# Kernel optimization log

Hardware: AMD Instinct MI355X
Metric: run time of the kernel (lower is better)

The kernel has to match this reference:

```python
"""One inference step of a 4-layer hybrid streaming encoder trunk (chunk-causal, CHUNK = 64).

Layer i uses token mixer (i mod 2): even layers = chunked band attention with a learned,
clipped relative-position bias (own chunk + 8 previous chunks); odd layers = Mamba-2 SSD
(grouped B/C, depthwise causal conv on x/B/C, chunked scan, SiLU gate, grouped RMSNorm).
Every layer is followed by a dense squared-ReLU MLP. Post-norm DeepNorm residuals:
x <- LayerNorm(ALPHA * x + sublayer(x)).

Inputs
  x_prompt    (BATCH, SEQ, D_MODEL)           first SEQ frames of new streams, positions 0..SEQ-1
  x_sample    (DEC_BATCH, DEC_SEQ, D_MODEL)   next frames of running streams, positions PAST_LEN..
  cache_k, cache_v (N_ATT_LAYERS, DEC_BATCH, min(WIN, PAST_LEN), N_HEADS, HEAD_DIM)
              newest K/V rows of the past still inside the 8-chunk left band
  state_ssm   (N_SSM_LAYERS, DEC_BATCH, SSM_HEADS, SSM_HEAD_DIM, D_STATE)  SSD recurrent state
  state_conv  (N_SSM_LAYERS, DEC_BATCH, CONV_WIDTH - 1, CONV_CH)          last x/B/C conv inputs
  then the weights (stacked per mixer type / per layer).

Output tuple
  y_prompt      (BATCH, SEQ, D_MODEL)
  y_sample      (DEC_BATCH, DEC_SEQ, D_MODEL)
  k_prompt      (N_ATT_LAYERS, BATCH, min(WIN, SEQ), N_HEADS, HEAD_DIM)   band K rows left by the prompt
  v_prompt      (N_ATT_LAYERS, BATCH, min(WIN, SEQ), N_HEADS, HEAD_DIM)
  ssm_prompt    (N_SSM_LAYERS, BATCH, SSM_HEADS, SSM_HEAD_DIM, D_STATE)
  conv_prompt   (N_SSM_LAYERS, BATCH, CONV_WIDTH - 1, CONV_CH)
  k_sample      (N_ATT_LAYERS, DEC_BATCH, DEC_SEQ, N_HEADS, HEAD_DIM)     new K rows of the sample frames
  v_sample      (N_ATT_LAYERS, DEC_BATCH, DEC_SEQ, N_HEADS, HEAD_DIM)
  ssm_sample    (N_SSM_LAYERS, DEC_BATCH, SSM_HEADS, SSM_HEAD_DIM, D_STATE)
  conv_sample   (N_SSM_LAYERS, DEC_BATCH, CONV_WIDTH - 1, CONV_CH)
"""
import math
import jax, jax.numpy as jnp
from jax import lax

D_MODEL = 1024
BATCH = 32
SEQ = 2048
DEPTH = 4
DEC_BATCH = 32
DEC_SEQ = 64
PAST_LEN = 4096

CHUNK = 64
N_LEFT_CHUNKS = 8
WIN = N_LEFT_CHUNKS * CHUNK
BAND = WIN + CHUNK
N_HEADS = 16
HEAD_DIM = D_MODEL // N_HEADS
REL_CLIP = 256
SSM_EXPAND = 2
D_INNER = SSM_EXPAND * D_MODEL
SSM_HEAD_DIM = 64
SSM_HEADS = D_INNER // SSM_HEAD_DIM
SSM_GROUPS = 8
HEADS_PER_GROUP = SSM_HEADS // SSM_GROUPS
D_STATE = 128
CONV_WIDTH = 4
CONV_CH = D_INNER + 2 * SSM_GROUPS * D_STATE
SSD_CHUNK = 64
D_FF = 4 * D_MODEL
N_ATT_LAYERS = (DEPTH + 1) // 2
N_SSM_LAYERS = DEPTH // 2
ALPHA = (2 * DEPTH) ** 0.25
BETA = (8 * DEPTH) ** -0.25
LN_EPS = 1e-5
RMS_EPS = 1e-5
NEG_INF = -1e30


def _layer_norm(x, g, b):
    xf = x.astype(jnp.float32)
    mu = jnp.mean(xf, axis=-1, keepdims=True)
    var = jnp.mean(jnp.square(xf - mu), axis=-1, keepdims=True)
    return ((xf - mu) * lax.rsqrt(var + LN_EPS) * g + b).astype(x.dtype)


def _band_attention(q, k, v, k_past, v_past, rel_table):
    """q,k,v: (B,T,H,Dh) new frames (first new frame is chunk-aligned);
    k_past,v_past: (B,P,H,Dh) newest P <= WIN past rows. Each query chunk attends to
    its own chunk and the 8 previous chunks, plus a per-head clipped relative bias."""
    bsz, t = q.shape[0], q.shape[1]
    p = k_past.shape[1]
    n_chunks = -(-t // CHUNK)
    pad_new = n_chunks * CHUNK - t
    qp = jnp.pad(q, ((0, 0), (0, pad_new), (0, 0), (0, 0)))
    kv_pad = ((0, 0), (WIN - p, pad_new), (0, 0), (0, 0))
    kbuf = jnp.pad(jnp.concatenate([k_past.astype(k.dtype), k], axis=1), kv_pad)
    vbuf = jnp.pad(jnp.concatenate([v_past.astype(v.dtype), v], axis=1), kv_pad)
    j = jnp.arange(BAND)
    r = jnp.arange(CHUNK)
    rel = jnp.clip(WIN + r[:, None] - j[None, :], -REL_CLIP, REL_CLIP) + REL_CLIP
    bias = rel_table[:, rel].astype(jnp.float32)
    scale = HEAD_DIM ** -0.5

    def one_chunk(c):
        start = c * CHUNK
        qc = lax.dynamic_slice_in_dim(qp, start, CHUNK, axis=1)
        kc = lax.dynamic_slice_in_dim(kbuf, start, BAND, axis=1)
        vc = lax.dynamic_slice_in_dim(vbuf, start, BAND, axis=1)
        s = jnp.einsum('bqhd,bkhd->bhqk', qc, kc).astype(jnp.float32) * scale + bias
        kidx = start + j
        valid = (kidx >= WIN - p) & (kidx < WIN + t)
        s = jnp.where(valid, s, NEG_INF)
        w = jax.nn.softmax(s, axis=-1).astype(vc.dtype)
        return jnp.einsum('bhqk,bkhd->bqhd', w, vc)

    out = lax.map(one_chunk, jnp.arange(n_chunks))
    out = jnp.moveaxis(out, 0, 1).reshape(bsz, n_chunks * CHUNK, N_HEADS, HEAD_DIM)
    return out[:, :t]


def _attention_mixer(x, k_past, v_past, w_qkv, rel_table, w_o):
    bsz, t, _ = x.shape
    qkv = (x @ w_qkv).reshape(bsz, t, 3, N_HEADS, HEAD_DIM)
    q, k, v = qkv[:, :, 0], qkv[:, :, 1], qkv[:, :, 2]
    o = _band_attention(q, k, v, k_past, v_past, rel_table)
    return (o.reshape(bsz, t, D_MODEL) @ w_o).astype(x.dtype), k, v


def _ssd_scan(xs, dt, a, bm, cm, h0):
    """Exact per-token SSD recurrence h_t = exp(dt_t a) h_{t-1} + dt_t x_t B_t^T, y_t = h_t C_t,
    evaluated in blocks of SSD_CHUNK. xs (B,T,G,R,P), dt (B,T,G,R), a (G,R),
    bm/cm (B,T,G,N), h0 (B,G,R,P,N). Zero-padded steps (dt = 0) leave the state unchanged."""
    bsz, t = xs.shape[0], xs.shape[1]
    n_chunks = -(-t // SSD_CHUNK)
    pad = n_chunks * SSD_CHUNK - t

    def to_chunks(u):
        u = jnp.pad(u, [(0, 0), (0, pad)] + [(0, 0)] * (u.ndim - 2))
        u = u.reshape((bsz, n_chunks, SSD_CHUNK) + u.shape[2:])
        return jnp.moveaxis(u, 1, 0)

    causal = jnp.tril(jnp.ones((SSD_CHUNK, SSD_CHUNK), dtype=bool))

    def step(h, inp):
        xc, dtc, bc, cc = inp
        cum = jnp.cumsum(dtc * a, axis=1)
        seg = cum[:, :, None] - cum[:, None, :]
        decay = jnp.exp(jnp.where(causal[None, :, :, None, None], seg, -jnp.inf))
        cb = jnp.einsum('btgn,bsgn->btsg', cc, bc)
        y = jnp.einsum('btsg,btsgr,bsgr,bsgrp->btgrp', cb, decay, dtc, xc)
        y = y + jnp.einsum('btgn,bgrpn->btgrp', cc, h) * jnp.exp(cum)[..., None]
        last = cum[:, -1]
        w_in = jnp.exp(last[:, None] - cum) * dtc
        h = h * jnp.exp(last)[..., None, None] + jnp.einsum('bsgn,bsgr,bsgrp->bgrpn', bc, w_in, xc)
        return h, y

    h, ys = lax.scan(step, h0, (to_chunks(xs), to_chunks(dt), to_chunks(bm), to_chunks(cm)))
    y = jnp.moveaxis(ys, 0, 1).reshape((bsz, n_chunks * SSD_CHUNK) + xs.shape[2:])[:, :t]
    return y, h


def _ssm_mixer(x, conv_state, ssm_state, w_in, conv_w, conv_b, dt_bias, a_log, d_skip, norm_w, w_out):
    bsz, t, _ = x.shape
    g, r, p, n = SSM_GROUPS, HEADS_PER_GROUP, SSM_HEAD_DIM, D_STATE
    proj = x @ w_in
    z = proj[..., :D_INNER]
    xbc = proj[..., D_INNER:D_INNER + CONV_CH]
    dt_raw = proj[..., D_INNER + CONV_CH:]
    xpad = jnp.concatenate([conv_state.astype(xbc.dtype), xbc], axis=1)
    conv = conv_b
    for kk in range(CONV_WIDTH):
        conv = conv + xpad[:, kk:kk + t] * conv_w[kk]
    new_conv = xpad[:, -(CONV_WIDTH - 1):]
    xbc = jax.nn.silu(conv)
    xs = xbc[..., :D_INNER].reshape(bsz, t, g, r, p)
    bm = xbc[..., D_INNER:D_INNER + g * n].reshape(bsz, t, g, n)
    cm = xbc[..., D_INNER + g * n:].reshape(bsz, t, g, n)
    dt = jax.nn.softplus((dt_raw + dt_bias).astype(jnp.float32)).reshape(bsz, t, g, r)
    a = -jnp.exp(a_log.astype(jnp.float32)).reshape(g, r)
    h0 = ssm_state.reshape(bsz, g, r, p, n).astype(jnp.float32)
    y, h = _ssd_scan(xs, dt, a, bm, cm, h0)
    y = y + d_skip.reshape(g, r)[..., None] * xs
    y = y.reshape(bsz, t, D_INNER) * jax.nn.silu(z.astype(jnp.float32))
    yg = y.reshape(bsz, t, g, D_INNER // g)
    yg = yg * lax.rsqrt(jnp.mean(jnp.square(yg), axis=-1, keepdims=True) + RMS_EPS)
    y = (yg.reshape(bsz, t, D_INNER) * norm_w).astype(x.dtype)
    return (y @ w_out).astype(x.dtype), new_conv, h.reshape(bsz, SSM_HEADS, SSM_HEAD_DIM, D_STATE)


def _mlp(x, w_up, w_down):
    return (jnp.square(jax.nn.relu(x @ w_up)) @ w_down).astype(x.dtype)


def setup_inputs(seed: int = 0) -> dict:
    key = jax.random.key(seed)
    ks = jax.random.split(key, 24)
    att_cache = min(WIN, PAST_LEN)

    def nrm(k, shape, s):
        return jax.random.normal(k, shape, jnp.float32) * s

    dt0 = jnp.exp(jax.random.uniform(ks[12], (N_SSM_LAYERS, SSM_HEADS), jnp.float32,
                                     math.log(1e-3), math.log(1e-1)))
    return {
        'x_prompt': nrm(ks[0], (BATCH, SEQ, D_MODEL), 1.0),
        'x_sample': nrm(ks[1], (DEC_BATCH, DEC_SEQ, D_MODEL), 1.0),
        'cache_k': nrm(ks[2], (N_ATT_LAYERS, DEC_BATCH, att_cache, N_HEADS, HEAD_DIM), 1.0),
        'cache_v': nrm(ks[3], (N_ATT_LAYERS, DEC_BATCH, att_cache, N_HEADS, HEAD_DIM), 1.0),
        'state_ssm': nrm(ks[4], (N_SSM_LAYERS, DEC_BATCH, SSM_HEADS, SSM_HEAD_DIM, D_STATE), 0.1),
        'state_conv': nrm(ks[5], (N_SSM_LAYERS, DEC_BATCH, CONV_WIDTH - 1, CONV_CH), 1.0),
        'w_qkv': nrm(ks[6], (N_ATT_LAYERS, D_MODEL, 3 * D_MODEL), D_MODEL ** -0.5),
        'rel_bias': nrm(ks[7], (N_ATT_LAYERS, N_HEADS, 2 * REL_CLIP + 1), 0.5),
        'w_attn_out': nrm(ks[8], (N_ATT_LAYERS, D_MODEL, D_MODEL), BETA * D_MODEL ** -0.5),
        'w_ssm_in': nrm(ks[9], (N_SSM_LAYERS, D_MODEL, D_INNER + CONV_CH + SSM_HEADS), D_MODEL ** -0.5),
        'conv_w': nrm(ks[10], (N_SSM_LAYERS, CONV_WIDTH, CONV_CH), CONV_WIDTH ** -0.5),
        'conv_b': nrm(ks[11], (N_SSM_LAYERS, CONV_CH), 0.02),
        'dt_bias': dt0 + jnp.log(-jnp.expm1(-dt0)),
        'a_log': jnp.log(jax.random.uniform(ks[13], (N_SSM_LAYERS, SSM_HEADS), jnp.float32, 1.0, 16.0)),
        'd_skip': 1.0 + nrm(ks[14], (N_SSM_LAYERS, SSM_HEADS), 0.1),
        'ssm_norm_w': 1.0 + nrm(ks[15], (N_SSM_LAYERS, D_INNER), 0.05),
        'w_ssm_out': nrm(ks[16], (N_SSM_LAYERS, D_INNER, D_MODEL), BETA * D_INNER ** -0.5),
        'ln_mix_g': 1.0 + nrm(ks[17], (DEPTH, D_MODEL), 0.05),
        'ln_mix_b': nrm(ks[18], (DEPTH, D_MODEL), 0.02),
        'w_ff_up': nrm(ks[19], (DEPTH, D_MODEL, D_FF), D_MODEL ** -0.5),
        'w_ff_down': nrm(ks[20], (DEPTH, D_FF, D_MODEL), BETA * D_FF ** -0.5),
        'ln_ff_g': 1.0 + nrm(ks[21], (DEPTH, D_MODEL), 0.05),
        'ln_ff_b': nrm(ks[22], (DEPTH, D_MODEL), 0.02),
    }


def reference(x_prompt, x_sample, cache_k, cache_v, state_ssm, state_conv,
              w_qkv, rel_bias, w_attn_out, w_ssm_in, conv_w, conv_b, dt_bias, a_log,
              d_skip, ssm_norm_w, w_ssm_out, ln_mix_g, ln_mix_b, w_ff_up, w_ff_down,
              ln_ff_g, ln_ff_b):
    bp = x_prompt.shape[0]
    keep = min(WIN, x_prompt.shape[1])
    xp, xs = x_prompt, x_sample
    kp_l, vp_l, ks_l, vs_l = [], [], [], []
    hp_l, cp_l, hs_l, cs_l = [], [], [], []
    for i in range(DEPTH):
        if i % 2 == 0:
            li = i // 2
            empty = jnp.zeros((bp, 0, N_HEADS, HEAD_DIM), xp.dtype)
            mp, kp, vp = _attention_mixer(xp, empty, empty, w_qkv[li], rel_bias[li], w_attn_out[li])
            ms, ksm, vsm = _attention_mixer(xs, cache_k[li], cache_v[li], w_qkv[li], rel_bias[li], w_attn_out[li])
            kp_l.append(kp[:, -keep:]); vp_l.append(vp[:, -keep:])
            ks_l.append(ksm); vs_l.append(vsm)
        else:
            li = i // 2
            args = (w_ssm_in[li], conv_w[li], conv_b[li], dt_bias[li], a_log[li], d_skip[li],
                    ssm_norm_w[li], w_ssm_out[li])
            conv0 = jnp.zeros((bp, CONV_WIDTH - 1, CONV_CH), xp.dtype)
            h00 = jnp.zeros((bp, SSM_HEADS, SSM_HEAD_DIM, D_STATE), jnp.float32)
            mp, cp, hp = _ssm_mixer(xp, conv0, h00, *args)
            ms, csm, hsm = _ssm_mixer(xs, state_conv[li], state_ssm[li], *args)
            hp_l.append(hp); cp_l.append(cp)
            hs_l.append(hsm); cs_l.append(csm)
        xp = _layer_norm(ALPHA * xp + mp, ln_mix_g[i], ln_mix_b[i])
        xs = _layer_norm(ALPHA * xs + ms, ln_mix_g[i], ln_mix_b[i])
        xp = _layer_norm(ALPHA * xp + _mlp(xp, w_ff_up[i], w_ff_down[i]), ln_ff_g[i], ln_ff_b[i])
        xs = _layer_norm(ALPHA * xs + _mlp(xs, w_ff_up[i], w_ff_down[i]), ln_ff_g[i], ln_ff_b[i])
    k_prompt = jnp.stack(kp_l)
    v_prompt = jnp.stack(vp_l)
    ssm_prompt = jnp.stack(hp_l)
    conv_prompt = jnp.stack(cp_l)
    k_sample = jnp.stack(ks_l)
    v_sample = jnp.stack(vs_l)
    ssm_sample = jnp.stack(hs_l)
    conv_sample = jnp.stack(cs_l)
    return (xp, xs, k_prompt, v_prompt, ssm_prompt, conv_prompt,
            k_sample, v_sample, ssm_sample, conv_sample)
```

## Files before the change

### kernel.hip

```cpp
#include <hip/hip_runtime.h>
#include <hip/hip_cooperative_groups.h>
#include <cstdio>
#include <cstdint>
namespace cg = cooperative_groups;
namespace pg8 {
#define PG8_LAS __attribute__((address_space(3)))
typedef unsigned short bf16_t;
typedef short bf16x8 __attribute__((ext_vector_type(8)));
typedef float f32x4 __attribute__((ext_vector_type(4)));
typedef unsigned u32x4 __attribute__((ext_vector_type(4)));
constexpr int BM = 256, BK = 64, HALF = 128, HTB = HALF * BK * 2  , STAGE_BYTES = 8 * HTB, NXCD = 8, WGM = 8;

__host__ __device__ __forceinline__ int lds_byte(int r, int c) { const int st = (r >> 4) * 2 + (c >> 5), rr = r & 15, cc = c & 31, ob = rr * 64 + cc * 2; return st * 1024 + (ob ^ (((ob >> 9) & 1) << 5)); }
__host__ __device__ __forceinline__ void stage_rc(int b, int& R, int& C) { const int st = b / 1024, sb = b % 1024, swz = sb ^ (((sb >> 9) & 1) << 5); R = (st >> 1) * 16 + swz / 64; C = (st & 1) * 32 + (swz % 64) / 2; }
__host__ __device__ __forceinline__ int perm32(int rho) { const int n = rho >> 4, i = rho & 15; return 8 * (i >> 2) + 4 * n + (i & 3); }

struct Unit { int pm, pn; };
struct Gemm { const bf16_t* A; const bf16_t* Bt; int M, N, K, lda; };

struct StaticOrder {
    int nM, nN, nwg, G, c;
    __host__ __device__ void init(int M, int N, int G_, int c_) { nM = M / BM; nN = N / BM; nwg = nM * nN; G = G_; c = c_; }
    __host__ __device__ bool next(int i, Unit& u) const {
        const long L = (long)i * G + c; if (L >= nwg) return false;
        int wgid = (int)L; { const int q = nwg / NXCD, r = nwg % NXCD, xcd = wgid % NXCD, off = wgid / NXCD; wgid = (xcd < r ? xcd * (q + 1) : r * (q + 1) + (xcd - r) * q) + off; }
        const int nig = WGM * nN, gid = wgid / nig, fm = gid * WGM, gsz = (nM - fm) < WGM ? (nM - fm) : WGM;
        u.pm = fm + ((wgid % nig) % gsz); u.pn = (wgid % nig) / gsz; return true;
    }
    __device__ __forceinline__ void a_ready(const Unit&) const {}
    __device__ __forceinline__ void done(const Unit&) const {}
};

__device__ __forceinline__ unsigned cvt_pk_bf16(float lo, float hi) { unsigned r; asm volatile("v_cvt_pk_bf16_f32 %0, %1, %2" : "=v"(r) : "v"(lo), "v"(hi)); return r; }
typedef float f32x2 __attribute__((ext_vector_type(2)));
template <class Epi, class Sched, bool ALIGN_EPI = false, bool SP2 = false>
__device__ __forceinline__ void gemm_phase(PG8_LAS unsigned char* lds, const Gemm g, const Sched& S, const Epi& E) {
    int tid_ = threadIdx.x; asm volatile("" : "+v"(tid_));
    const int tid = tid_, wid = __builtin_amdgcn_readfirstlane(tid >> 6), lane = tid & 63, wr = wid >> 2, wc = wid & 3, fr = lane & 15, fq = lane >> 4;
    const int K = g.K, nt = K / BK;
    unsigned voffA[2], voffB[2];
#pragma unroll
    for (int i = 0; i < 2; ++i) { int R, C; stage_rc(tid * 16 + i * 8192, R, C); const int Rb = Epi::PERM ? ((R & ~31) + perm32(R & 31)) : R;
        voffA[i] = (unsigned)(R * g.lda + C) * 2u; voffB[i] = (unsigned)(Rb * K + C) * 2u; }
    const size_t kstep = (size_t)(BK * 2);
    const size_t hstepA = (size_t)HALF * g.lda * 2, hstepB = (size_t)HALF * K * 2;
    const size_t tstepA = 2 * hstepA, tstepB = 2 * hstepB;
    const unsigned ldsw = (unsigned)wid * 1024u;
    const int aoff = lds_byte(wr * 64 + fr, fq * 8), boff = lds_byte(wc * 32 + fr, fq * 8);
#define PG8_SA(b, h) (((b) * 2 + (h)) * HTB)
#define PG8_SB(b, h) ((4 + (b) * 2 + (h)) * HTB)
#define PG8_STAGE(bufoff, gbase, voff) do { _Pragma("unroll") for (int _i = 0; _i < 2; ++_i) \
        __builtin_amdgcn_global_load_lds((const unsigned*)((const char*)(gbase) + (voff)[_i]), (PG8_LAS unsigned*)(lds + (bufoff) + ldsw + _i * 8192), 16, 0, 0); } while (0)
#define PG8_LDA(dst, b, h) do { _Pragma("unroll") for (int m = 0; m < 4; ++m) _Pragma("unroll") for (int k = 0; k < 2; ++k) dst[m][k] = *(const PG8_LAS bf16x8*)(lds + PG8_SA(b, h) + aoff + m * 2048 + k * 1024); } while (0)
#define PG8_LDB(dst, b, h) do { _Pragma("unroll") for (int n = 0; n < 2; ++n) _Pragma("unroll") for (int k = 0; k < 2; ++k) dst[n][k] = *(const PG8_LAS bf16x8*)(lds + PG8_SB(b, h) + boff + n * 2048 + k * 1024); } while (0)
#define PG8_MMA(ai, bj, At, Bt) do { __builtin_amdgcn_s_setprio(1); _Pragma("unroll") for (int m = 0; m < 4; ++m) _Pragma("unroll") for (int n = 0; n < 2; ++n) _Pragma("unroll") for (int k = 0; k < 2; ++k) \
        acc[ai][bj][m][n] = __builtin_amdgcn_mfma_f32_16x16x32_bf16(Bt[n][k], At[m][k], acc[ai][bj][m][n], 0, 0, 0); __builtin_amdgcn_s_setprio(0); } while (0)
#define PG8_WAIT_V(n) asm volatile("s_waitcnt vmcnt(" #n ")" ::: "memory")
#define PG8_WAIT_L(n) asm volatile("s_waitcnt lgkmcnt(" #n ")" ::: "memory")
#define PG8_BAR __builtin_amdgcn_s_barrier()
#define PG8_SCHED __builtin_amdgcn_sched_barrier(0)
    Unit cur, nxt; int ui = 0;
    if (!S.next(0, cur)) return;
    f32x4 acc[2][2][4][2];
#pragma unroll
    for (int a = 0; a < 2; ++a)
#pragma unroll
        for (int b = 0; b < 2; ++b)
#pragma unroll
            for (int m = 0; m < 4; ++m)
#pragma unroll
                for (int n = 0; n < 2; ++n) acc[a][b][m][n] = (f32x4){0.f, 0.f, 0.f, 0.f};
    bf16x8 At[4][2], B0[2][2], B1[2][2];
    const char* cA = (const char*)g.A + (size_t)cur.pm * tstepA; const char* cB = (const char*)g.Bt + (size_t)cur.pn * tstepB;
    S.a_ready(cur);
    if constexpr (Epi::HAS_PF) E.prefetch(cur, tid);
    if constexpr (SP2) {
        PG8_STAGE(PG8_SB(0, 0), cB, voffB); PG8_STAGE(PG8_SB(0, 1), cB + hstepB, voffB); PG8_STAGE(PG8_SA(0, 0), cA, voffA); PG8_STAGE(PG8_SA(0, 1), cA + hstepA, voffA);
        if (wr == 1) PG8_BAR;
        PG8_WAIT_V(2); PG8_BAR;
        PG8_STAGE(PG8_SB(1, 0), cB + kstep, voffB); PG8_STAGE(PG8_SA(1, 0), cA + kstep, voffA); PG8_STAGE(PG8_SB(1, 1), cB + hstepB + kstep, voffB);
        PG8_WAIT_V(6); PG8_BAR;
    } else {
        PG8_STAGE(PG8_SB(0, 0), cB, voffB); PG8_STAGE(PG8_SA(0, 0), cA, voffA); PG8_STAGE(PG8_SB(0, 1), cB + hstepB, voffB); PG8_STAGE(PG8_SA(0, 1), cA + hstepA, voffA);
        if (wr == 1) PG8_BAR;
        PG8_WAIT_V(4); PG8_BAR;
        PG8_STAGE(PG8_SB(1, 0), cB + kstep, voffB); PG8_STAGE(PG8_SA(1, 0), cA + kstep, voffA); PG8_STAGE(PG8_SB(1, 1), cB + hstepB + kstep, voffB);
        PG8_WAIT_V(6); PG8_BAR;
    }
    for (;;) {
        const bool has_next = S.next(ui + 1, nxt);
        const char* nA = has_next ? (const char*)g.A + (size_t)nxt.pm * tstepA : cA; const char* nB = has_next ? (const char*)g.Bt + (size_t)nxt.pn * tstepB : cB;
        for (int t = 0; t < nt; t += 2) {
            const bool last = (t == nt - 2);
            if constexpr (Epi::HAS_WARM) { if (t == nt - 8) E.warm(cur, wid, lane, lds + 141312); }
            const char* a1 = cA + (size_t)(t + 1) * kstep;
            const char* a2 = last ? nA : cA + (size_t)(t + 2) * kstep; const char* b2 = last ? nB : cB + (size_t)(t + 2) * kstep;
            const char* a3 = a2 + kstep; const char* b3 = b2 + kstep;
            if (last && has_next) S.a_ready(nxt);
            if constexpr (SP2) {
            PG8_LDB(B0, 0, 0); PG8_LDB(B1, 0, 1); PG8_SCHED; PG8_LDA(At, 0, 0); PG8_STAGE(PG8_SA(1, 1), a1 + hstepA, voffA);
            PG8_WAIT_V(8); PG8_WAIT_L(0); PG8_BAR; PG8_MMA(0, 0, At, B0); PG8_MMA(0, 1, At, B1); PG8_BAR; PG8_SCHED;
            PG8_LDA(At, 0, 1); PG8_STAGE(PG8_SB(0, 0), b2, voffB); PG8_STAGE(PG8_SB(0, 1), b2 + hstepB, voffB); PG8_STAGE(PG8_SA(0, 0), a2, voffA);
            PG8_WAIT_V(8); PG8_WAIT_L(0); PG8_BAR; PG8_MMA(1, 0, At, B0); PG8_MMA(1, 1, At, B1); PG8_BAR; PG8_SCHED;
            PG8_LDB(B0, 1, 0); PG8_LDB(B1, 1, 1); PG8_SCHED; PG8_LDA(At, 1, 0); PG8_STAGE(PG8_SA(0, 1), a2 + hstepA, voffA);
            PG8_WAIT_V(8); PG8_WAIT_L(0); PG8_BAR; PG8_MMA(0, 0, At, B0); PG8_MMA(0, 1, At, B1); PG8_BAR; PG8_SCHED;
            PG8_LDA(At, 1, 1); PG8_STAGE(PG8_SB(1, 0), b3, voffB); PG8_STAGE(PG8_SB(1, 1), b3 + hstepB, voffB); PG8_STAGE(PG8_SA(1, 0), a3, voffA);
            PG8_WAIT_V(8); PG8_WAIT_L(0); PG8_BAR; PG8_MMA(1, 0, At, B0); PG8_MMA(1, 1, At, B1); PG8_BAR; PG8_SCHED;
            } else {
            PG8_LDB(B0, 0, 0); PG8_SCHED; PG8_LDA(At, 0, 0); PG8_STAGE(PG8_SA(1, 1), a1 + hstepA, voffA);
            PG8_WAIT_L(8); PG8_BAR; PG8_WAIT_L(0); PG8_MMA(0, 0, At, B0); PG8_BAR; PG8_SCHED;
            PG8_LDB(B1, 0, 1); PG8_STAGE(PG8_SB(0, 0), b2, voffB);
            PG8_BAR; PG8_WAIT_L(0); PG8_MMA(0, 1, At, B1); PG8_BAR;
            PG8_LDA(At, 0, 1); PG8_STAGE(PG8_SA(0, 0), a2, voffA);
            PG8_BAR; PG8_WAIT_L(0); PG8_MMA(1, 0, At, B0); PG8_BAR; PG8_SCHED;
            PG8_STAGE(PG8_SB(0, 1), b2 + hstepB, voffB);
            PG8_WAIT_V(6); PG8_BAR; PG8_MMA(1, 1, At, B1); PG8_BAR;
            PG8_LDB(B0, 1, 0); PG8_SCHED; PG8_LDA(At, 1, 0); PG8_STAGE(PG8_SA(0, 1), a2 + hstepA, voffA);
            PG8_WAIT_L(8); PG8_BAR; PG8_WAIT_L(0); PG8_MMA(0, 0, At, B0); PG8_BAR; PG8_SCHED;
            PG8_LDB(B1, 1, 1); PG8_STAGE(PG8_SB(1, 0), b3, voffB);
            PG8_BAR; PG8_WAIT_L(0); PG8_MMA(0, 1, At, B1); PG8_BAR;
            PG8_LDA(At, 1, 1); PG8_STAGE(PG8_SA(1, 0), a3, voffA);
            PG8_BAR; PG8_WAIT_L(0); PG8_MMA(1, 0, At, B0); PG8_BAR; PG8_SCHED;
            PG8_STAGE(PG8_SB(1, 1), b3 + hstepB, voffB);
            PG8_WAIT_V(6); PG8_BAR; PG8_MMA(1, 1, At, B1); PG8_BAR;
            }
        }
        if constexpr (ALIGN_EPI) { if (wr == 0) PG8_BAR; }
        if constexpr (!Epi::AFTER_DRAIN) { E(acc, cur, wr, wc, fr, fq); S.done(cur); }
        if (!has_next) break;
#pragma unroll
        for (int a = 0; a < 2; ++a)
#pragma unroll
            for (int b = 0; b < 2; ++b)
#pragma unroll
                for (int m = 0; m < 4; ++m)
#pragma unroll
                    for (int n = 0; n < 2; ++n) acc[a][b][m][n] = (f32x4){0.f, 0.f, 0.f, 0.f};
        cur = nxt; cA = nA; cB = nB; ++ui;
        if constexpr (Epi::HAS_PF) E.prefetch(cur, tid);
        if constexpr (ALIGN_EPI) { if (wr == 1) PG8_BAR; }
    }
    PG8_WAIT_V(0);
    if constexpr (!ALIGN_EPI) { if (wr == 0) PG8_BAR; }
    PG8_BAR;
    if constexpr (Epi::AFTER_DRAIN) { E.fused(acc, cur, wr, wc, fr, fq, lds, wid, lane); S.done(cur); }
#undef PG8_SA
#undef PG8_SB
#undef PG8_STAGE
#undef PG8_LDA
#undef PG8_LDB
#undef PG8_MMA
#undef PG8_WAIT_V
#undef PG8_WAIT_L
#undef PG8_BAR
#undef PG8_SCHED
}
}
#define LAS __attribute__((address_space(3)))
typedef unsigned short bf16;
typedef float f32x4 __attribute__((ext_vector_type(4)));
typedef float f32x16 __attribute__((ext_vector_type(16)));
typedef short bf16x8 __attribute__((ext_vector_type(8)));
typedef short s16x4 __attribute__((ext_vector_type(4)));
typedef unsigned u32x4 __attribute__((ext_vector_type(4)));
typedef unsigned u32x2 __attribute__((ext_vector_type(2)));
typedef float f32x2_t __attribute__((ext_vector_type(2)));
typedef __bf16 bf16x2_t __attribute__((ext_vector_type(2)));

constexpr int D = 1024, MP = 65536, MS = 2048, M = MP + MS, DFF = 4096;
constexpr int LDP = 6144, NPROJ = 6176, NPROJ_PAD = 6400;
constexpr float ALPHA = 1.6817928305074290f, LN_EPS = 1e-5f, RMS_EPS = 1e-5f, LOG2E = 1.4426950408889634f;
constexpr size_t O_KP = 69206016, O_VP = 102760448, O_HP = 136314880, O_CP = 153092096, O_KS = 153878528, O_VS = 158072832, O_HS = 162267136, O_CS = 179044352;
constexpr size_t MiB = 1u << 20;
constexpr size_t WS_WA = 1 * MiB, WS_WB = 14 * MiB, WS_WUP = 18 * MiB, WS_WDN = 26 * MiB, WS_XB = 34 * MiB, WS_DT = 166 * MiB, WS_BIG = 175 * MiB;
constexpr size_t WS_O = WS_BIG + 396 * MiB, WS_CK = WS_BIG + 528 * MiB, WS_CV = WS_BIG + 560 * MiB, WS_END = WS_BIG + 792 * MiB;
constexpr size_t WS_AUX = WS_END, WS_ST0 = WS_AUX, WS_ST1 = WS_AUX + 2304 * 1024, WS_CSA = WS_AUX + 4608 * 1024, WS_BWA = WS_CSA + 32 * 1024, WS_CSU = WS_CSA + 64 * 1024, WS_BWU = WS_CSA + 80 * 1024, WS_MR0 = WS_AUX + 4736 * 1024, WS_MR1 = WS_AUX + 5312 * 1024, WS_WDN1 = WS_AUX + 6 * MiB, WS_END2 = WS_AUX + 14 * MiB;
constexpr float FXS = 1048576.f, FXI = 1.f / 1048576.f;
typedef long long i64x2_t __attribute__((ext_vector_type(2)));
constexpr int LDS_BYTES = 147456;

__device__ __forceinline__ unsigned pk2(float lo, float hi) { f32x2_t v = {lo, hi}; bf16x2_t b = __builtin_convertvector(v, bf16x2_t); return __builtin_bit_cast(unsigned, b); }
__device__ __forceinline__ float bf2f(unsigned short u) { return __uint_as_float((unsigned)u << 16); }
__device__ __forceinline__ float bflo(unsigned u) { return __uint_as_float(u << 16); }
__device__ __forceinline__ float bfhi(unsigned u) { return __uint_as_float(u & 0xffff0000u); }
__device__ __forceinline__ float fexp2(float x) { return __builtin_amdgcn_exp2f(x); }
__device__ __forceinline__ float frcp(float x) { return __builtin_amdgcn_rcpf(x); }
__device__ __forceinline__ float silu_f(float v) { return v * frcp(1.0f + fexp2(-v * LOG2E)); }
__device__ __forceinline__ int crow(int r, int hi) { return (r & 3) + 8 * (r >> 2) + 4 * hi; }
__device__ __forceinline__ bf16x8 pack8(const f32x16& x, int s) {
    u32x4 p; p.x = pk2(x[8 * s], x[8 * s + 1]); p.y = pk2(x[8 * s + 2], x[8 * s + 3]); p.z = pk2(x[8 * s + 4], x[8 * s + 5]); p.w = pk2(x[8 * s + 6], x[8 * s + 7]);
    return __builtin_bit_cast(bf16x8, p);
}
#define MFMA32(a, b, c) __builtin_amdgcn_mfma_f32_32x32x16_bf16((a), (b), (c), 0, 0, 0)
__device__ __forceinline__ float wave_sum(float v) {
#pragma unroll
    for (int o = 1; o < 64; o <<= 1) v += __shfl_xor(v, o);
    return v;
}

namespace pg8 {
struct RowNorm {
    const float* st; const float* cs; const float* bw; float* mr_out;
    PG8_LAS float* T;
    float mu[2][4], rs[2][4]; f32x4 c[2][2], b[2][2];
    __device__ __forceinline__ void load(const Unit& u, int wr, int wc, int fr, int fq, const f32x4 pfa, const f32x4 pfb) {
        if (!st) return;
        const int tid = (wr * 4 + wc) * 64 + fq * 16 + fr;
        if (tid < 256) { const float mean = ((pfa[0] + pfa[2]) + (pfb[0] + pfb[2])) * (1.f / 1024.f), var = ((pfa[1] + pfa[3]) + (pfb[1] + pfb[3])) * (1.f / 1024.f) - mean * mean;
            const f32x2_t mrv = {mean, 1.0f / sqrtf(var + LN_EPS)};
            *(PG8_LAS f32x2_t*)(T + 2 * tid) = mrv;
            if (mr_out && u.pn == 0) *(f32x2_t*)(mr_out + 2 * (unsigned)(u.pm * BM + tid)) = mrv; }
        const int cb = u.pn * BM + wc * 32 + 8 * fq;
#pragma unroll
        for (int bj = 0; bj < 2; ++bj)
#pragma unroll
            for (int n = 0; n < 2; ++n) { c[bj][n] = *(const f32x4*)(cs + cb + bj * HALF + 4 * n); b[bj][n] = *(const f32x4*)(bw + cb + bj * HALF + 4 * n); }
        asm volatile("s_waitcnt lgkmcnt(0)" ::: "memory"); __builtin_amdgcn_s_barrier(); asm volatile("" ::: "memory");
#pragma unroll
        for (int ai = 0; ai < 2; ++ai)
#pragma unroll
            for (int m = 0; m < 4; ++m) { const f32x2_t v = *(const PG8_LAS f32x2_t*)(T + 2 * (ai * HALF + wr * 64 + m * 16 + fr)); mu[ai][m] = v.x; rs[ai][m] = v.y; }
    }
    __device__ __forceinline__ f32x4 apply(const f32x4 a, int ai, int m, int bj, int n) const { return st ? (a - c[bj][n] * mu[ai][m]) * rs[ai][m] + b[bj][n] : a; }
};
#define PG8_PF_MEMBERS mutable f32x4 pfa, pfb; static constexpr bool HAS_PF = true, HAS_WARM = false; \
    __device__ __forceinline__ void prefetch(const Unit& u, int tid) const { if (st && tid < 256) { const float* sp = st + 8 * (unsigned)(u.pm * BM + tid); pfa = *(const f32x4*)sp; pfb = *(const f32x4*)(sp + 4); } }
struct EpiQKV {
    static constexpr bool PERM = true, AFTER_DRAIN = false;
    bf16_t* QKV; float* out; int li; const float* st; const float* cs; const float* bw; float* mr_out; PG8_LAS float* T; PG8_PF_MEMBERS
    __device__ __forceinline__ void operator()(const f32x4 (&acc)[2][2][4][2], const Unit& u, int wr, int wc, int fr, int fq) const {
        asm volatile("" : "+v"(fr));
        RowNorm rn; rn.st = st; rn.cs = cs; rn.bw = bw; rn.mr_out = mr_out; rn.T = T; rn.load(u, wr, wc, fr, fq, pfa, pfb);
        float* fdst = nullptr;
        if (u.pn >= 4) {
            const bool isv = u.pn >= 8;
            if (u.pm < 256) { const int b = u.pm >> 3, tt = u.pm & 7; if (tt >= 6) fdst = out + (isv ? O_VP : O_KP) + ((size_t)(li * 32 + b) * 512 + (size_t)(tt - 6) * 256) * 1024; }
            else fdst = out + (isv ? O_VS : O_KS) + ((size_t)li * 2048 + (size_t)(u.pm - 256) * 256) * 1024;
        }
        const int col0 = u.pn * BM + wc * 32 + 8 * fq, colk = (u.pn & 3) * BM + wc * 32 + 8 * fq;
#pragma unroll
        for (int ai = 0; ai < 2; ++ai)
#pragma unroll
            for (int m = 0; m < 4; ++m) { const int rl = ai * HALF + wr * 64 + m * 16 + fr; bf16_t* rowp = QKV + (unsigned)((u.pm * BM + rl) * 3072 + col0);
#pragma unroll
                for (int bj = 0; bj < 2; ++bj) { const f32x4 v0 = rn.apply(acc[ai][bj][m][0], ai, m, bj, 0), v1 = rn.apply(acc[ai][bj][m][1], ai, m, bj, 1);
                    u32x4 w; w.x = pk2(v0[0], v0[1]); w.y = pk2(v0[2], v0[3]); w.z = pk2(v1[0], v1[1]); w.w = pk2(v1[2], v1[3]);
                    *(u32x4*)(rowp + bj * HALF) = w;
                    if (fdst) { float* fp = fdst + (unsigned)(rl * 1024 + colk + bj * HALF); *(f32x4*)fp = v0; *(f32x4*)(fp + 4) = v1; } }
                asm volatile("" ::: "memory"); }
    }
};
struct EpiBf16Plain {
    static constexpr bool PERM = true, AFTER_DRAIN = false;
    bf16_t* O; int ldc; int relu2; const float* st; const float* cs; const float* bw; float* mr_out; PG8_LAS float* T; PG8_PF_MEMBERS
    __device__ __forceinline__ void operator()(const f32x4 (&acc)[2][2][4][2], const Unit& u, int wr, int wc, int fr, int fq) const {
        asm volatile("" : "+v"(fr));
        RowNorm rn; rn.st = st; rn.cs = cs; rn.bw = bw; rn.mr_out = mr_out; rn.T = T; rn.load(u, wr, wc, fr, fq, pfa, pfb);
        const int col0 = u.pn * BM + wc * 32 + 8 * fq;
#pragma unroll
        for (int ai = 0; ai < 2; ++ai)
#pragma unroll
            for (int m = 0; m < 4; ++m) { const int rl = ai * HALF + wr * 64 + m * 16 + fr; bf16_t* rowp = O + (unsigned)((u.pm * BM + rl) * ldc + col0);
#pragma unroll
                for (int bj = 0; bj < 2; ++bj) { f32x4 v0 = rn.apply(acc[ai][bj][m][0], ai, m, bj, 0), v1 = rn.apply(acc[ai][bj][m][1], ai, m, bj, 1);
                    if (relu2) { v0 = __builtin_elementwise_max(v0, (f32x4){0.f, 0.f, 0.f, 0.f}); v1 = __builtin_elementwise_max(v1, (f32x4){0.f, 0.f, 0.f, 0.f}); v0 = v0 * v0; v1 = v1 * v1; }
                    u32x4 w; w.x = pk2(v0[0], v0[1]); w.y = pk2(v0[2], v0[3]); w.z = pk2(v1[0], v1[1]); w.w = pk2(v1[2], v1[3]);
                    *(u32x4*)(rowp + bj * HALF) = w; } }
    }
};
struct EpiSsmIn {
    static constexpr bool PERM = true, AFTER_DRAIN = false;
    bf16_t* P; float* DT; const float* st; const float* cs; const float* bw; float* mr_out; PG8_LAS float* T; PG8_PF_MEMBERS
    __device__ __forceinline__ void operator()(const f32x4 (&acc)[2][2][4][2], const Unit& u, int wr, int wc, int fr, int fq) const {
        asm volatile("" : "+v"(fr));
        RowNorm rn; rn.st = st; rn.cs = cs; rn.bw = bw; rn.mr_out = mr_out; rn.T = T; rn.load(u, wr, wc, fr, fq, pfa, pfb);
        if (u.pn < 24) {
            const int col0 = u.pn * BM + wc * 32 + 8 * fq;
#pragma unroll
            for (int ai = 0; ai < 2; ++ai)
#pragma unroll
                for (int m = 0; m < 4; ++m) { const int rl = ai * HALF + wr * 64 + m * 16 + fr; bf16_t* rowp = P + (unsigned)((u.pm * BM + rl) * LDP + col0);
#pragma unroll
                    for (int bj = 0; bj < 2; ++bj) { const f32x4 v0 = rn.apply(acc[ai][bj][m][0], ai, m, bj, 0), v1 = rn.apply(acc[ai][bj][m][1], ai, m, bj, 1);
                        u32x4 w; w.x = pk2(v0[0], v0[1]); w.y = pk2(v0[2], v0[3]); w.z = pk2(v1[0], v1[1]); w.w = pk2(v1[2], v1[3]);
                        *(u32x4*)(rowp + bj * HALF) = w; }
                    asm volatile("" ::: "memory"); }
        } else if (wc == 0) {
#pragma unroll
            for (int ai = 0; ai < 2; ++ai)
#pragma unroll
                for (int m = 0; m < 4; ++m) { const int rl = ai * HALF + wr * 64 + m * 16 + fr; float* fp = DT + (unsigned)((u.pm * BM + rl) * 32 + 8 * fq);
                    *(f32x4*)fp = rn.apply(acc[ai][0][m][0], ai, m, 0, 0); *(f32x4*)(fp + 4) = rn.apply(acc[ai][0][m][1], ai, m, 0, 1); }
        }
    }
};
struct EpiResid {
    static constexpr bool PERM = true, AFTER_DRAIN = false, HAS_PF = false, HAS_WARM = true;
    __device__ __forceinline__ void warm(const Unit& u, int wid, int lane, PG8_LAS unsigned char* dummy) const {
#pragma unroll
        for (int i = 0; i < 2; ++i) { const int line = wid * 128 + i * 64 + lane, row = line >> 2, seg = line & 3;
            const char* gp = (const char*)XB + ((size_t)(unsigned)((u.pm * BM + row) * D + u.pn * BM)) * 2 + seg * 128;
            __builtin_amdgcn_global_load_lds((const unsigned*)gp, (PG8_LAS unsigned*)(dummy + wid * 256), 4, 0, 0); }
    }
    bf16_t* XB; const float* st_in; const float* gin; const float* bin; float* st_out; PG8_LAS float* P;
    static constexpr int DEPTH = 1;
    __device__ __forceinline__ void operator()(const f32x4 (&acc)[2][2][4][2], const Unit& u, int wr, int wc, int fr, int fq) const {
        asm volatile("" : "+v"(fr));
        const int col0 = u.pn * BM + wc * 32 + 8 * fq;
        const unsigned rowb0 = (unsigned)(u.pm * BM + wr * 64 + fr);
        PG8_LAS float* GB = P + 3072;
        { const int tid_ = (wr * 4 + wc) * 64 + fq * 16 + fr;
          if (st_in && tid_ < 64) { const f32x4 gg = *(const f32x4*)(gin + u.pn * BM + 4 * tid_), bb = *(const f32x4*)(bin + u.pn * BM + 4 * tid_);
              *(PG8_LAS f32x4*)(GB + 4 * tid_) = gg; *(PG8_LAS f32x4*)(GB + 256 + 4 * tid_) = bb; } }
        if (st_in) { asm volatile("s_waitcnt lgkmcnt(0)" ::: "memory"); __builtin_amdgcn_s_barrier(); asm volatile("" ::: "memory"); }
        const int cl = wc * 32 + 8 * fq;
#pragma unroll
        for (int ai = 0; ai < 2; ++ai) {
            u32x4 xv[4][2]; f32x2_t mr[4];
#pragma unroll
            for (int m = 0; m < 4; ++m) { const unsigned row_ = rowb0 + (unsigned)(ai * HALF + m * 16); const bf16_t* rp_ = XB + row_ * D + col0;
                xv[m][0] = *(const u32x4*)rp_; xv[m][1] = *(const u32x4*)(rp_ + HALF);
                if (st_in) mr[m] = *(const f32x2_t*)(st_in + 2 * row_); else mr[m] = (f32x2_t){0.f, 1.f}; }
            asm volatile("" ::: "memory");
#pragma unroll
            for (int m = 0; m < 4; ++m) {
                const unsigned row = rowb0 + (unsigned)(ai * HALF + m * 16);
                bf16_t* rowb = XB + row * D + col0;
                float mean = 0.f, rstd = 1.f;
                if (st_in) { mean = mr[m].x; rstd = mr[m].y; }
                float s1 = 0.f, s2 = 0.f;
#pragma unroll
                for (int bj = 0; bj < 2; ++bj) {
                    const u32x4 xw = xv[m][bj];
                    f32x4 x0 = (f32x4){bflo(xw.x), bfhi(xw.x), bflo(xw.y), bfhi(xw.y)}, x1 = (f32x4){bflo(xw.z), bfhi(xw.z), bflo(xw.w), bfhi(xw.w)};
                    if (st_in) { int c_ = cl + bj * HALF; asm volatile("" : "+v"(c_));
                        const f32x4 g0 = *(const PG8_LAS f32x4*)(GB + c_), g1 = *(const PG8_LAS f32x4*)(GB + c_ + 4), b0 = *(const PG8_LAS f32x4*)(GB + 256 + c_), b1 = *(const PG8_LAS f32x4*)(GB + 256 + c_ + 4);
                        x0 = (x0 - mean) * rstd * g0 + b0; x1 = (x1 - mean) * rstd * g1 + b1; }
                    const f32x4 v0 = x0 * ALPHA + acc[ai][bj][m][0], v1 = x1 * ALPHA + acc[ai][bj][m][1];
                    u32x4 w; w.x = pk2(v0[0], v0[1]); w.y = pk2(v0[2], v0[3]); w.z = pk2(v1[0], v1[1]); w.w = pk2(v1[2], v1[3]); *(u32x4*)(rowb + bj * HALF) = w;
                    s1 += ((v0[0] + v0[1]) + (v0[2] + v0[3])) + ((v1[0] + v1[1]) + (v1[2] + v1[3]));
                    s2 += ((v0[0] * v0[0] + v0[1] * v0[1]) + (v0[2] * v0[2] + v0[3] * v0[3])) + ((v1[0] * v1[0] + v1[1] * v1[1]) + (v1[2] * v1[2] + v1[3] * v1[3])); }
                s1 += __shfl_xor(s1, 16); s2 += __shfl_xor(s2, 16); s1 += __shfl_xor(s1, 32); s2 += __shfl_xor(s2, 32);
                if (fq == 0) *(PG8_LAS f32x2_t*)(P + ((ai * HALF + wr * 64 + m * 16 + fr) * 4 + wc) * 2) = (f32x2_t){s1, s2};
            }
            asm volatile("" ::: "memory");
        }
        asm volatile("s_waitcnt lgkmcnt(0)" ::: "memory"); __builtin_amdgcn_s_barrier(); asm volatile("" ::: "memory");
        const int tid = (wr * 4 + wc) * 64 + fq * 16 + fr;
        if (tid < 256) { const f32x4 qa = *(const PG8_LAS f32x4*)(P + tid * 8), qb = *(const PG8_LAS f32x4*)(P + tid * 8 + 4);
            *(f32x2_t*)(st_out + 8 * (unsigned)(u.pm * BM + tid) + 2 * u.pn) = (f32x2_t){(qa[0] + qa[2]) + (qb[0] + qb[2]), (qa[1] + qa[3]) + (qb[1] + qb[3])}; }
    }
};
}
#define XB_TMO      128
#define XB_XCNT(j)  (256  + 64 * (j))
#define XB_XSUB(j)  (1280 + 64 * (j))
#define XB_XGEN(j)  (2304 + 64 * (j))
#define XB_TOP      3328
#define XB_TOPGEN   3392
#define XCD_BAR_WORDS 3456
#define XB_SPIN_CAP (1u << 18)

__device__ __forceinline__ unsigned xb_ld(unsigned* p)              { return __hip_atomic_load(p, __ATOMIC_RELAXED, __HIP_MEMORY_SCOPE_AGENT); }
__device__ __forceinline__ unsigned xb_add(unsigned* p, unsigned v) { return __hip_atomic_fetch_add(p, v, __ATOMIC_RELAXED, __HIP_MEMORY_SCOPE_AGENT); }
__device__ __forceinline__ unsigned xb_xcc_id() { return (unsigned)__builtin_amdgcn_s_getreg((3 << 11) | 20) & 0xFu; }
#define XB_SPIN(cond, bar) do { unsigned _sp = 0; while (cond) { __builtin_amdgcn_s_sleep(1); \
    if ((++_sp & 255u) == 0u) { if (xb_ld(&(bar)[XB_TMO])) break; if (_sp > XB_SPIN_CAP) { atomicAdd(&(bar)[XB_TMO], 1u); break; } } } } while (0)

struct XcdBarrier {
    unsigned* bar; unsigned x;
    volatile LAS unsigned* st;
};

__device__ __forceinline__ XcdBarrier xcd_barrier_post(unsigned* bar, volatile LAS unsigned* st) {
    XcdBarrier b; b.bar = bar; b.x = xb_xcc_id(); b.st = st;
    if (threadIdx.x == 0) (void)xb_add(&bar[XB_XCNT(b.x)], 1u);
    return b;
}
__device__ __forceinline__ void xcd_barrier_complete(unsigned* bar, unsigned x, unsigned& nloc, unsigned& nx) {
    const unsigned G = gridDim.x * gridDim.y * gridDim.z;
    unsigned sum, cnt, mine, sp = 0u;
    for (;;) {
        sum = 0u; cnt = 0u; mine = 0u;
#pragma unroll
        for (unsigned j = 0; j < 16; ++j) { const unsigned c = xb_ld(&bar[XB_XCNT(j)]); sum += c; cnt += (c > 0u) ? 1u : 0u; mine = (j == x) ? c : mine; }
        if (sum == G) break;
        __builtin_amdgcn_s_sleep(1);
        if ((++sp & 255u) == 0u) { if (xb_ld(&bar[XB_TMO])) break; if (sp > XB_SPIN_CAP) { atomicAdd(&bar[XB_TMO], 1u); break; } }
    }
    nloc = mine > 0u ? mine : 1u; nx = cnt > 0u ? cnt : 1u;
}

__device__ __forceinline__ void xcd_barrier(const XcdBarrier& b) {
    asm volatile("s_waitcnt vmcnt(0)" ::: "memory");
    __syncthreads();
    if (threadIdx.x == 0) {
        unsigned* bar = b.bar;
        __builtin_amdgcn_s_waitcnt(0);
        unsigned nloc = b.st[0], nx = b.st[1];
        if (nloc == 0u) { xcd_barrier_complete(bar, b.x, nloc, nx); b.st[0] = nloc; b.st[1] = nx; }
        const unsigned old = xb_add(&bar[XB_XSUB(b.x)], 1u);
        const unsigned gen = old / nloc;
        if (old + 1u == (gen + 1u) * nloc) {
            __builtin_amdgcn_fence(__ATOMIC_RELEASE, "agent");
            asm volatile("s_waitcnt vmcnt(0)" ::: "memory");
            const unsigned og = xb_add(&bar[XB_TOP], 1u);
            const unsigned tg = og / nx;
            if (og + 1u == (tg + 1u) * nx) xb_add(&bar[XB_TOPGEN], 1u);
            else XB_SPIN(xb_ld(&bar[XB_TOPGEN]) == tg, bar);
            __builtin_amdgcn_fence(__ATOMIC_ACQUIRE, "agent");
            xb_add(&bar[XB_XGEN(b.x)], 1u);
            asm volatile("s_waitcnt vmcnt(0)" ::: "memory");
        } else {
            XB_SPIN(xb_ld(&bar[XB_XGEN(b.x)]) == gen, bar);
            __builtin_amdgcn_fence(__ATOMIC_ACQUIRE, "agent");
            asm volatile("s_waitcnt vmcnt(0)" ::: "memory");
        }
    }
    __syncthreads();
}

struct Args { const float* in[25]; int ph_lo, ph_hi; };
#define AIN(k) (a.in[(k) + z])
struct Frame { unsigned char* lds; int tid, lane, wave, G, bid; };

__device__ __forceinline__ void transpose_item(const float* W, int K, int N, bf16* WT, float* scr, int item, int lane) {
    const int nblk = N / 32, kb = item / nblk, nb = item % nblk, k0 = 64 * kb, n0 = 32 * nb;
#pragma unroll 8
    for (int i = 0; i < 32; ++i) { const int kk = 2 * i + (lane >> 5); scr[kk * 33 + (lane & 31)] = W[(size_t)(k0 + kk) * N + n0 + (lane & 31)]; }
    asm volatile("s_waitcnt lgkmcnt(0)" ::: "memory");
    const int c = lane & 7;
#pragma unroll
    for (int j = 0; j < 4; ++j) { const int n = (lane >> 3) + 8 * j; const float* s = scr + (8 * c) * 33 + n;
        u32x4 o; o.x = pk2(s[0 * 33], s[1 * 33]); o.y = pk2(s[2 * 33], s[3 * 33]); o.z = pk2(s[4 * 33], s[5 * 33]); o.w = pk2(s[6 * 33], s[7 * 33]);
        *(u32x4*)(WT + (size_t)(n0 + n) * K + k0 + 8 * c) = o; }
    asm volatile("s_waitcnt lgkmcnt(0)" ::: "memory");
}
__device__ __forceinline__ void transpose_fold_item(const float* W, int K, int N, bf16* WT, const float* g, const float* b, float* cs, float* bw, float* scr, int nb, int lane) {
    const int n0 = 32 * nb; float csp = 0.f, bwp = 0.f;
    for (int k0 = 0; k0 < K; k0 += 64) {
#pragma unroll 8
        for (int i = 0; i < 32; ++i) { const int kk = 2 * i + (lane >> 5); const float w = W[(size_t)(k0 + kk) * N + n0 + (lane & 31)];
            const float wg = w * g[k0 + kk]; const float wr = bflo(pk2(wg, 0.f) & 0xffffu); scr[kk * 33 + (lane & 31)] = wr; csp += wr; bwp += w * b[k0 + kk]; }
        asm volatile("s_waitcnt lgkmcnt(0)" ::: "memory");
        const int c = lane & 7;
#pragma unroll
        for (int j = 0; j < 4; ++j) { const int n = (lane >> 3) + 8 * j; const float* s = scr + (8 * c) * 33 + n;
            u32x4 o; o.x = pk2(s[0 * 33], s[1 * 33]); o.y = pk2(s[2 * 33], s[3 * 33]); o.z = pk2(s[4 * 33], s[5 * 33]); o.w = pk2(s[6 * 33], s[7 * 33]);
            *(u32x4*)(WT + (size_t)(n0 + n) * K + k0 + 8 * c) = o; }
        asm volatile("s_waitcnt lgkmcnt(0)" ::: "memory");
    }
    csp += __shfl_xor(csp, 32); bwp += __shfl_xor(bwp, 32);
    if (lane < 32) { cs[n0 + lane] = csp; bw[n0 + lane] = bwp; }
}
__device__ __forceinline__ void cvt_stream(const float* src, bf16* dst, size_t n, size_t gtid, size_t gthreads) {
    for (size_t i = gtid * 8; i < n; i += gthreads * 8) { const f32x4 a = *(const f32x4*)(src + i), b = *(const f32x4*)(src + i + 4);
        u32x4 o; o.x = pk2(a[0], a[1]); o.y = pk2(a[2], a[3]); o.z = pk2(b[0], b[1]); o.w = pk2(b[2], b[3]); *(u32x4*)(dst + i) = o; }
}
__device__ __forceinline__ void convert_phase(const Frame& F, const Args& a, int z, int L) {
    unsigned char* ws = (unsigned char*)AIN(24); float* outp = (float*)AIN(23); const int li = L >> 1; const bool ssm = (L & 1);
    float* scr = (float*)(F.lds + F.wave * 16384);
    const int gw = F.bid * 8 + F.wave, NGW = F.G * 8;
    const float* Wa = ssm ? AIN(9) + (size_t)li * D * NPROJ : AIN(6) + (size_t)li * D * 3072; const int Na = ssm ? NPROJ : 3072;
    const float* Wb = ssm ? AIN(16) + (size_t)li * 2048 * D : AIN(8) + (size_t)li * D * D; const int Kb = ssm ? 2048 : D;
    const float* Wu = AIN(19) + (size_t)L * D * DFF; const float* Wd = AIN(20) + (size_t)L * DFF * D;
    const bool foldA = (L > 0);
    const float* gA = AIN(21) + (L - 1) * D; const float* bA = AIN(22) + (L - 1) * D;
    const float* gU = AIN(17) + L * D; const float* bU = AIN(18) + L * D;
    const int Ia = foldA ? Na / 32 : (D / 64) * (Na / 32), Ib = (Kb / 64) * (D / 32), Iu = DFF / 32, Id = (DFF / 64) * (D / 32);
    const int NIT = Ia + Ib + Iu + Id;
    for (int it = gw; it < NIT; it += NGW) {
        int r = it;
        if (r < Iu) { transpose_fold_item(Wu, D, DFF, (bf16*)(ws + WS_WUP), gU, bU, (float*)(ws + WS_CSU), (float*)(ws + WS_BWU), scr, r, F.lane); continue; } r -= Iu;
        if (r < Ia) { if (foldA) transpose_fold_item(Wa, D, Na, (bf16*)(ws + WS_WA), gA, bA, (float*)(ws + WS_CSA), (float*)(ws + WS_BWA), scr, r, F.lane);
                      else transpose_item(Wa, D, Na, (bf16*)(ws + WS_WA), scr, r, F.lane); continue; } r -= Ia;
        if (r < Ib) { transpose_item(Wb, Kb, D, (bf16*)(ws + WS_WB), scr, r, F.lane); continue; } r -= Ib;
        transpose_item(Wd, DFF, D, (bf16*)(ws + WS_WDN), scr, r, F.lane);
    }
    const size_t gtid = (size_t)F.bid * 512 + F.tid, gth = (size_t)F.G * 512;
    if (!ssm) {
        cvt_stream(AIN(2) + (size_t)li * 32 * 512 * 1024, (bf16*)(ws + WS_CK), (size_t)32 * 512 * 1024, gtid, gth);
        cvt_stream(AIN(3) + (size_t)li * 32 * 512 * 1024, (bf16*)(ws + WS_CV), (size_t)32 * 512 * 1024, gtid, gth);
    }
    if (L == 0) {
        const size_t n = (size_t)M * D, np = (size_t)MP * D;
        bf16* XB = (bf16*)(ws + WS_XB);
        for (size_t i = gtid * 8; i < n; i += gth * 8) { const float* src = i < np ? AIN(0) + i : AIN(1) + (i - np);
            const f32x4 x0 = *(const f32x4*)src, x1 = *(const f32x4*)(src + 4);
            u32x4 o; o.x = pk2(x0[0], x0[1]); o.y = pk2(x0[2], x0[3]); o.z = pk2(x1[0], x1[1]); o.w = pk2(x1[2], x1[3]); *(u32x4*)(XB + i) = o; }
    }
}
__device__ __forceinline__ void ln_phase(const Frame& F, float* X, const bf16* XB, const float* g, const float* b) {
    const int gw = F.bid * 8 + F.wave, NGW = F.G * 8;
    f32x4 gv[4], bv[4];
#pragma unroll
    for (int j = 0; j < 4; ++j) { gv[j] = *(const f32x4*)(g + 4 * F.lane + 256 * j); bv[j] = *(const f32x4*)(b + 4 * F.lane + 256 * j); }
    for (int m = gw; m < M; m += NGW) {
        f32x4* xr = (f32x4*)(X + (size_t)m * D) + F.lane;
        const u32x2* xb = (const u32x2*)(XB + (size_t)m * D) + F.lane;
        f32x4 v[4]; float s = 0.f;
#pragma unroll
        for (int j = 0; j < 4; ++j) { const u32x2 w = xb[64 * j]; v[j] = (f32x4){bflo(w.x), bfhi(w.x), bflo(w.y), bfhi(w.y)}; s += (v[j][0] + v[j][1]) + (v[j][2] + v[j][3]); }
        const float mean = wave_sum(s) * (1.f / D); float s2 = 0.f;
#pragma unroll
        for (int j = 0; j < 4; ++j) { v[j] = v[j] - mean; s2 += (v[j][0] * v[j][0] + v[j][1] * v[j][1]) + (v[j][2] * v[j][2] + v[j][3] * v[j][3]); }
        const float rstd = 1.f / sqrtf(wave_sum(s2) * (1.f / D) + LN_EPS);
#pragma unroll
        for (int j = 0; j < 4; ++j) xr[64 * j] = v[j] * rstd * gv[j] + bv[j];
    }
}

__device__ __forceinline__ void attn_phase(const Frame& F, const float* relb, const bf16* QKV, const bf16* CK, const bf16* CV, bf16* O) {
    float* tbl = (float*)F.lds;
    for (int i = F.tid; i < 16 * 513; i += 512) tbl[i] = relb[i] * LOG2E;
    __syncthreads();
    unsigned char* vt = F.lds + 36864 + F.wave * 9216;
    const int lane = F.lane, l31 = lane & 31, hh = lane >> 5;
    const int i16 = lane & 15, q4 = i16 >> 2, p4 = i16 & 3, dblk = (lane >> 4) & 1;
    const int gw = F.bid * 8 + F.wave, NGW = F.G * 8;
    constexpr int NITEM = (32 * 32 + 32) * 32;
    constexpr float C2 = 0.125f * LOG2E;
    for (int it = gw; it < NITEM; it += NGW) {
        const bool smp = it >= 32768;
        const int r = smp ? it - 32768 : it;
        const int qh = r & 1, h = (r >> 1) & 15, c = smp ? 0 : (r >> 5) & 31, b = smp ? (r >> 5) : (r >> 10);
        const size_t qrow0 = smp ? (size_t)MP + b * 64 + 32 * qh : (size_t)b * 2048 + 64 * c + 32 * qh;
        bf16x8 qf[4];
#pragma unroll
        for (int ks = 0; ks < 4; ++ks) qf[ks] = *(const bf16x8*)(QKV + (qrow0 + l31) * 3072 + h * 64 + 16 * ks + 8 * hh);
        f32x16 o0, o1;
#pragma unroll
        for (int i = 0; i < 16; ++i) { o0[i] = 0.f; o1[i] = 0.f; }
        float mrun = -1e30f, lsum = 0.f;
        const float* tb = tbl + h * 513;
        const float cbias = tb[512];
        const int jb0 = smp ? 0 : (c >= 8 ? 0 : 8 - c);
#define ATT_SRC(jb_, Kp_, Vp_, pitch_) do { \
            if (!smp) { Kp_ = QKV + ((size_t)b * 2048 + 64 * (c - 8 + (jb_))) * 3072 + 1024 + h * 64; Vp_ = Kp_ + 1024; pitch_ = 3072; } \
            else if ((jb_) < 8) { Kp_ = CK + ((size_t)b * 512 + 64 * (jb_)) * 1024 + h * 64; Vp_ = CV + ((size_t)b * 512 + 64 * (jb_)) * 1024 + h * 64; pitch_ = 1024; } \
            else { Kp_ = QKV + ((size_t)MP + b * 64) * 3072 + 1024 + h * 64; Vp_ = Kp_ + 1024; pitch_ = 3072; } } while (0)
#define ATT_LOAD(kf_, vr_, jb_) do { const bf16 *Kp_, *Vp_; int pitch_; ATT_SRC(jb_, Kp_, Vp_, pitch_); \
            _Pragma("unroll") for (int rb = 0; rb < 2; ++rb) _Pragma("unroll") for (int ks = 0; ks < 4; ++ks) kf_[rb][ks] = *(const bf16x8*)(Kp_ + (size_t)(32 * rb + l31) * pitch_ + 16 * ks + 8 * hh); \
            _Pragma("unroll") for (int i = 0; i < 8; ++i) vr_[i] = *(const bf16x8*)(Vp_ + (size_t)(8 * i + (lane >> 3)) * pitch_ + 8 * (lane & 7)); } while (0)
        bf16x8 kf[2][4], vr[8], kn[2][4], vn[8];
        ATT_LOAD(kf, vr, jb0);
        for (int jb = jb0; jb <= 8; ++jb) {
            if (jb < 8) ATT_LOAD(kn, vn, jb + 1);
            asm volatile("" ::: "memory");
#pragma unroll
            for (int i = 0; i < 8; ++i) *(bf16x8*)(vt + ((8 * i + (lane >> 3)) * 72 + 8 * (lane & 7)) * 2) = vr[i];
            asm volatile("" ::: "memory");
            f32x16 s0, s1;
#pragma unroll
            for (int i = 0; i < 16; ++i) { s0[i] = 0.f; s1[i] = 0.f; }
#pragma unroll
            for (int ks = 0; ks < 4; ++ks) { s0 = MFMA32(kf[0][ks], qf[ks], s0); s1 = MFMA32(kf[1][ks], qf[ks], s1); }
            if (jb <= 3) {
#pragma unroll
                for (int i = 0; i < 16; ++i) { s0[i] = s0[i] * C2 + cbias; s1[i] = s1[i] * C2 + cbias; }
            } else {
                const int dbase = 64 * (8 - jb) + 32 * qh + l31 + 256;
#pragma unroll
                for (int i = 0; i < 16; ++i) { const int k0 = crow(i, hh); int i0 = dbase - k0, i1 = dbase - k0 - 32; i0 = i0 > 512 ? 512 : i0; i1 = i1 > 512 ? 512 : i1;
                    s0[i] = s0[i] * C2 + tb[i0]; s1[i] = s1[i] * C2 + tb[i1]; }
            }
            float mx = s0[0];
#pragma unroll
            for (int i = 1; i < 16; ++i) mx = fmaxf(mx, s0[i]);
#pragma unroll
            for (int i = 0; i < 16; ++i) mx = fmaxf(mx, s1[i]);
            mx = fmaxf(mx, __shfl_xor(mx, 32));
            const float mnew = fmaxf(mrun, mx), alpha = fexp2(mrun - mnew);
            mrun = mnew;
            float ps = 0.f;
#pragma unroll
            for (int i = 0; i < 16; ++i) { s0[i] = fexp2(s0[i] - mnew); s1[i] = fexp2(s1[i] - mnew); ps += s0[i] + s1[i]; }
            lsum = lsum * alpha + ps;
#pragma unroll
            for (int i = 0; i < 16; ++i) { o0[i] *= alpha; o1[i] *= alpha; }
#pragma unroll
            for (int rb = 0; rb < 2; ++rb)
#pragma unroll
                for (int s2 = 0; s2 < 2; ++s2) {
                    const bf16x8 pf = pack8(rb ? s1 : s0, s2);
                    const int k0 = 32 * rb + 16 * s2 + 4 * hh + q4;
#pragma unroll
                    for (int db = 0; db < 2; ++db) {
                        const int cb = 32 * db + 16 * dblk + 4 * p4;
                        const s16x4 lo = __builtin_amdgcn_ds_read_tr16_b64_v4i16((LAS s16x4*)(vt + (k0 * 72 + cb) * 2));
                        const s16x4 hi = __builtin_amdgcn_ds_read_tr16_b64_v4i16((LAS s16x4*)(vt + ((k0 + 8) * 72 + cb) * 2));
                        const bf16x8 va = __builtin_shufflevector(lo, hi, 0, 1, 2, 3, 4, 5, 6, 7);
                        if (db == 0) o0 = MFMA32(va, pf, o0); else o1 = MFMA32(va, pf, o1);
                    }
                }
            asm volatile("" ::: "memory");
#pragma unroll
            for (int rb = 0; rb < 2; ++rb)
#pragma unroll
                for (int ks = 0; ks < 4; ++ks) kf[rb][ks] = kn[rb][ks];
#pragma unroll
            for (int i = 0; i < 8; ++i) vr[i] = vn[i];
        }
#undef ATT_LOAD
#undef ATT_SRC
        const float inv = 1.0f / (lsum + __shfl_xor(lsum, 32));
        bf16* orow = O + (qrow0 + l31) * D + h * 64 + 4 * hh;
#pragma unroll
        for (int i4 = 0; i4 < 4; ++i4) {
            u32x2 w0; w0.x = pk2(o0[4 * i4] * inv, o0[4 * i4 + 1] * inv); w0.y = pk2(o0[4 * i4 + 2] * inv, o0[4 * i4 + 3] * inv); *(u32x2*)(orow + 8 * i4) = w0;
            u32x2 w1; w1.x = pk2(o1[4 * i4] * inv, o1[4 * i4 + 1] * inv); w1.y = pk2(o1[4 * i4 + 2] * inv, o1[4 * i4 + 3] * inv); *(u32x2*)(orow + 32 + 8 * i4) = w1;
        }
    }
}
constexpr int SX_XT = 0, SX_XWT = 36864, SX_BT = 73728, SX_BS = 92160, SX_CS = 109568, SX_DT = 126976, SX_CUM = SX_DT + 1024, SX_WIN = SX_DT + 2048, SX_PART = SX_DT + 3072;
__device__ __forceinline__ void ssd_phase(const Frame& F, const Args& a, int z, int li, bf16* PROJ, const float* DT, bf16* dryXB) {
    float* outp = (float*)AIN(23);
    unsigned char* lds = F.lds;
    bf16* Xt = (bf16*)(lds + SX_XT); bf16* Xwt = (bf16*)(lds + SX_XWT); bf16* Bt = (bf16*)(lds + SX_BT); bf16* Bs = (bf16*)(lds + SX_BS); bf16* Cs = (bf16*)(lds + SX_CS);
    float* dts = (float*)(lds + SX_DT); float* cums = (float*)(lds + SX_CUM); float* wins = (float*)(lds + SX_WIN); float* part = (float*)(lds + SX_PART);
    const int tid = F.tid, lane = F.lane, wave = F.wave, l31 = lane & 31, hh = lane >> 5;
    const int r = wave >> 1, half = wave & 1;
    const float* conv_w = AIN(10) + (size_t)li * 4 * 4096; const float* conv_b = AIN(11) + (size_t)li * 4096;
    const float* dt_bias = AIN(12) + li * 32; const float* a_log = AIN(13) + li * 32; const float* d_skip = AIN(14) + li * 32; const float* norm_w = AIN(15) + (size_t)li * 2048;
    for (int item = F.bid; item < 512; item += F.G) {
        const bool smp = item >= 256; const int bg = item & 255, b = bg >> 3, g = bg & 7;
        const size_t row0 = smp ? (size_t)MP + b * 64 : (size_t)b * 2048; const int nchunks = smp ? 1 : 32;
        const int hglob = g * 4 + r;
        const float Dr = d_skip[hglob];
        f32x16 hT[4];
        const size_t hoff = (((size_t)(li * 32 + b) * 32 + hglob) * 64 + 32 * half + l31) * 128 + 4 * hh;
        if (smp) { const float* hs = AIN(4) + hoff;
#pragma unroll
            for (int nb = 0; nb < 4; ++nb)
#pragma unroll
                for (int i4 = 0; i4 < 4; ++i4) { const f32x4 v = *(const f32x4*)(hs + 32 * nb + 8 * i4); hT[nb][4 * i4] = v[0]; hT[nb][4 * i4 + 1] = v[1]; hT[nb][4 * i4 + 2] = v[2]; hT[nb][4 * i4 + 3] = v[3]; }
        } else {
#pragma unroll
            for (int nb = 0; nb < 4; ++nb)
#pragma unroll
                for (int i = 0; i < 16; ++i) hT[nb][i] = 0.f;
        }
        float dt_pf = (tid < 256) ? DT[(row0 + lane) * 32 + g * 4 + wave] : 0.f;
#pragma unroll 1
        for (int c = 0; c < nchunks; ++c) {
            const size_t rowc = row0 + 64 * c;
            int lane_ = F.lane; asm volatile("" : "+v"(lane_));
            const int lane = lane_, l31 = lane & 31, hh = lane >> 5, tid = wave * 64 + lane;
            const int role = lane < 32 ? 0 : (lane < 48 ? 1 : 2);
            const int chbase = role == 0 ? g * 256 + 8 * lane : (role == 1 ? 2048 + g * 128 + 8 * (lane - 32) : 3072 + g * 128 + 8 * (lane - 48));
            if (tid < 256) {
                const int hr = g * 4 + wave;
                const float raw = dt_pf + dt_bias[hr];
                if (c + 1 < nchunks) dt_pf = DT[(rowc + 64 + lane) * 32 + hr];
                const float dt = raw > 20.f ? raw : log1pf(__expf(raw));
                const float am = -__expf(a_log[hr]) * LOG2E;
                float v = dt * am;
#pragma unroll
                for (int o = 1; o < 64; o <<= 1) { const float n = __shfl_up(v, o); if (lane >= o) v += n; }
                const float last = __shfl(v, 63);
                dts[wave * 64 + lane] = dt; cums[wave * 64 + lane] = v; wins[wave * 64 + lane] = fexp2(last - v) * dt;
            }
            __syncthreads();
            {
                const bf16* src = PROJ + 2048 + chbase;
                u32x4 raw[11];
#pragma unroll
                for (int i = 0; i < 11; ++i) {
                    const int rr = 8 * wave - 3 + i;
                    if (rr >= 0 || c > 0) raw[i] = *(const u32x4*)(src + (size_t)((long)rowc + rr) * LDP);
                    else if (!smp) raw[i] = (u32x4){0u, 0u, 0u, 0u};
                    else { const float* sc = AIN(5) + ((size_t)(li * 32 + b) * 3 + (3 + rr)) * 4096 + chbase; const f32x4 s0 = *(const f32x4*)sc, s1 = *(const f32x4*)(sc + 4);
                        raw[i] = (u32x4){pk2(s0[0], s0[1]), pk2(s0[2], s0[3]), pk2(s1[0], s1[1]), pk2(s1[2], s1[3])}; }
                }
                if (c == nchunks - 1 && wave == 7) {
                    float* co = outp + (smp ? O_CS : O_CP) + ((size_t)(li * 32 + b) * 3) * 4096 + chbase;
#pragma unroll
                    for (int k = 0; k < 3; ++k) { const u32x4 rw = raw[8 + k];
                        *(f32x4*)(co + k * 4096) = (f32x4){bflo(rw.x), bfhi(rw.x), bflo(rw.y), bfhi(rw.y)}; *(f32x4*)(co + k * 4096 + 4) = (f32x4){bflo(rw.z), bfhi(rw.z), bflo(rw.w), bfhi(rw.w)}; }
                }
                float win8[8];
                { const float* wp = wins + (lane < 32 ? (lane >> 3) : 0) * 64 + 8 * wave;
                  const f32x4 wa = *(const f32x4*)wp, wb = *(const f32x4*)(wp + 4);
                  win8[0] = wa[0]; win8[1] = wa[1]; win8[2] = wa[2]; win8[3] = wa[3]; win8[4] = wb[0]; win8[5] = wb[1]; win8[6] = wb[2]; win8[7] = wb[3]; }
#pragma unroll
                for (int hb = 0; hb < 2; ++hb) {
                    f32x4 wv[4], bvv;
#pragma unroll
                    for (int k = 0; k < 4; ++k) wv[k] = *(const f32x4*)(conv_w + k * 4096 + chbase + 4 * hb);
                    bvv = *(const f32x4*)(conv_b + chbase + 4 * hb);
                    unsigned pc[4][4];
#pragma unroll
                    for (int e4 = 0; e4 < 4; ++e4) {
                        const int e = 4 * hb + e4;
                        float xv[11];
#pragma unroll
                        for (int i = 0; i < 11; ++i) { const unsigned wd = raw[i][e >> 1]; xv[i] = (e & 1) ? bfhi(wd) : bflo(wd); }
                        const float w0 = wv[0][e4], w1 = wv[1][e4], w2 = wv[2][e4], w3 = wv[3][e4], bb = bvv[e4];
                        float o[8];
#pragma unroll
                        for (int j = 0; j < 8; ++j) o[j] = silu_f(bb + w0 * xv[j] + w1 * xv[j + 1] + w2 * xv[j + 2] + w3 * xv[j + 3]);
#pragma unroll
                        for (int j2 = 0; j2 < 4; ++j2) pc[e4][j2] = pk2(o[2 * j2], o[2 * j2 + 1]);
                        if (role == 0) {
                            *(u32x4*)(Xt + (8 * lane + e) * 72 + 8 * wave) = (u32x4){pc[e4][0], pc[e4][1], pc[e4][2], pc[e4][3]};
                            *(u32x4*)(Xwt + (8 * lane + e) * 72 + 8 * wave) = (u32x4){pk2(o[0] * win8[0], o[1] * win8[1]), pk2(o[2] * win8[2], o[3] * win8[3]), pk2(o[4] * win8[4], o[5] * win8[5]), pk2(o[6] * win8[6], o[7] * win8[7])};
                        } else if (role == 1) {
                            *(u32x4*)(Bt + (8 * (lane - 32) + e) * 72 + 8 * wave) = (u32x4){pc[e4][0], pc[e4][1], pc[e4][2], pc[e4][3]};
                        }
                    }
                    if (role != 0) {
                        bf16* dst = (role == 1 ? Bs + 8 * (lane - 32) : Cs + 8 * (lane - 48)) + (8 * wave) * 136 + 4 * hb;
#pragma unroll
                        for (int j2 = 0; j2 < 4; ++j2) {
                            u32x2 lo, hi;
                            lo.x = __builtin_amdgcn_perm(pc[1][j2], pc[0][j2], 0x05040100u); hi.x = __builtin_amdgcn_perm(pc[1][j2], pc[0][j2], 0x07060302u);
                            lo.y = __builtin_amdgcn_perm(pc[3][j2], pc[2][j2], 0x05040100u); hi.y = __builtin_amdgcn_perm(pc[3][j2], pc[2][j2], 0x07060302u);
                            *(u32x2*)(dst + (2 * j2) * 136) = lo; *(u32x2*)(dst + (2 * j2 + 1) * 136) = hi;
                        }
                    }
                }
            }
            __syncthreads();
            bf16* zr0 = PROJ + (rowc + l31) * LDP + g * 256 + 64 * r + 32 * half + 4 * hh; bf16* zr1 = zr0 + (size_t)32 * LDP;
            u32x2 zp0[4], zp1[4];
#pragma unroll
            for (int i4 = 0; i4 < 4; ++i4) { zp0[i4] = *(const u32x2*)(zr0 + 8 * i4); zp1[i4] = *(const u32x2*)(zr1 + 8 * i4); }
            f32x16 cb00, cb01, cb11;
#pragma unroll
            for (int i = 0; i < 16; ++i) { cb00[i] = 0.f; cb01[i] = 0.f; cb11[i] = 0.f; }
#pragma unroll
            for (int ns = 0; ns < 8; ++ns) {
                const bf16x8 a0 = *(const bf16x8*)(Bs + l31 * 136 + 16 * ns + 8 * hh), a1 = *(const bf16x8*)(Bs + (32 + l31) * 136 + 16 * ns + 8 * hh);
                const bf16x8 c0 = *(const bf16x8*)(Cs + l31 * 136 + 16 * ns + 8 * hh), c1 = *(const bf16x8*)(Cs + (32 + l31) * 136 + 16 * ns + 8 * hh);
                cb00 = MFMA32(a0, c0, cb00); cb01 = MFMA32(a0, c1, cb01); cb11 = MFMA32(a1, c1, cb11);
            }
            const float* cumr = cums + r * 64; const float* dtr = dts + r * 64;
            const float cum_t0 = cumr[l31], cum_t1 = cumr[32 + l31];
#pragma unroll
            for (int i4 = 0; i4 < 4; ++i4) {
                const f32x4 cs0 = *(const f32x4*)(cumr + 8 * i4 + 4 * hh), cs1 = *(const f32x4*)(cumr + 32 + 8 * i4 + 4 * hh);
                const f32x4 ds0 = *(const f32x4*)(dtr + 8 * i4 + 4 * hh), ds1 = *(const f32x4*)(dtr + 32 + 8 * i4 + 4 * hh);
#pragma unroll
                for (int j = 0; j < 4; ++j) { const int i = 4 * i4 + j, s = 8 * i4 + 4 * hh + j;
                    float v00 = cb00[i] * fexp2(fminf(cum_t0 - cs0[j], 0.f)) * ds0[j]; v00 = (s <= l31) ? v00 : 0.f; v00 += (s == l31) ? Dr : 0.f; cb00[i] = v00;
                    cb01[i] = cb01[i] * fexp2(fminf(cum_t1 - cs0[j], 0.f)) * ds0[j];
                    float v11 = cb11[i] * fexp2(fminf(cum_t1 - cs1[j], 0.f)) * ds1[j]; v11 = (s <= l31) ? v11 : 0.f; v11 += (s == l31) ? Dr : 0.f; cb11[i] = v11; }
            }
            f32x16 y0, y1;
#pragma unroll
            for (int i = 0; i < 16; ++i) { y0[i] = 0.f; y1[i] = 0.f; }
#pragma unroll
            for (int nb = 0; nb < 4; ++nb)
#pragma unroll
                for (int s2 = 0; s2 < 2; ++s2) {
                    const bf16x8 ha = pack8(hT[nb], s2);
                    const int n0 = 32 * nb + 16 * s2 + 4 * hh;
                    const s16x4 c0l = *(const s16x4*)(Cs + l31 * 136 + n0), c0h = *(const s16x4*)(Cs + l31 * 136 + n0 + 8);
                    const s16x4 c1l = *(const s16x4*)(Cs + (32 + l31) * 136 + n0), c1h = *(const s16x4*)(Cs + (32 + l31) * 136 + n0 + 8);
                    y0 = MFMA32(ha, __builtin_shufflevector(c0l, c0h, 0, 1, 2, 3, 4, 5, 6, 7), y0);
                    y1 = MFMA32(ha, __builtin_shufflevector(c1l, c1h, 0, 1, 2, 3, 4, 5, 6, 7), y1);
                }
            { const float e0 = fexp2(cum_t0), e1 = fexp2(cum_t1);
#pragma unroll
              for (int i = 0; i < 16; ++i) { y0[i] *= e0; y1[i] *= e1; } }
            { const bf16* xrow = Xt + (64 * r + 32 * half + l31) * 72;
#pragma unroll
              for (int s2 = 0; s2 < 2; ++s2) {
                  const s16x4 x0l = *(const s16x4*)(xrow + 16 * s2 + 4 * hh), x0h = *(const s16x4*)(xrow + 16 * s2 + 4 * hh + 8);
                  const s16x4 x1l = *(const s16x4*)(xrow + 32 + 16 * s2 + 4 * hh), x1h = *(const s16x4*)(xrow + 32 + 16 * s2 + 4 * hh + 8);
                  const bf16x8 xa0 = __builtin_shufflevector(x0l, x0h, 0, 1, 2, 3, 4, 5, 6, 7), xa1 = __builtin_shufflevector(x1l, x1h, 0, 1, 2, 3, 4, 5, 6, 7);
                  y0 = MFMA32(xa0, pack8(cb00, s2), y0);
                  y1 = MFMA32(xa0, pack8(cb01, s2), y1);
                  y1 = MFMA32(xa1, pack8(cb11, s2), y1);
              } }
            {
                float ss0 = 0.f, ss1 = 0.f;
#pragma unroll
                for (int i4 = 0; i4 < 4; ++i4) {
                    const u32x2 z0 = zp0[i4], z1 = zp1[i4];
                    const float za[4] = {bflo(z0.x), bfhi(z0.x), bflo(z0.y), bfhi(z0.y)}, zb[4] = {bflo(z1.x), bfhi(z1.x), bflo(z1.y), bfhi(z1.y)};
#pragma unroll
                    for (int j = 0; j < 4; ++j) { const float v0 = y0[4 * i4 + j] * silu_f(za[j]), v1 = y1[4 * i4 + j] * silu_f(zb[j]); y0[4 * i4 + j] = v0; y1[4 * i4 + j] = v1; ss0 += v0 * v0; ss1 += v1 * v1; }
                }
                ss0 += __shfl_xor(ss0, 32); ss1 += __shfl_xor(ss1, 32);
                if (hh == 0) { part[l31 * 8 + wave] = ss0; part[(32 + l31) * 8 + wave] = ss1; }
                __syncthreads();
                const f32x4 pa = *(const f32x4*)(part + l31 * 8), pb = *(const f32x4*)(part + l31 * 8 + 4), pc = *(const f32x4*)(part + (32 + l31) * 8), pd = *(const f32x4*)(part + (32 + l31) * 8 + 4);
                const float t0 = ((pa[0] + pa[1]) + (pa[2] + pa[3])) + ((pb[0] + pb[1]) + (pb[2] + pb[3])), t1 = ((pc[0] + pc[1]) + (pc[2] + pc[3])) + ((pd[0] + pd[1]) + (pd[2] + pd[3]));
                const float r0 = 1.0f / sqrtf(t0 * (1.f / 256.f) + RMS_EPS), r1 = 1.0f / sqrtf(t1 * (1.f / 256.f) + RMS_EPS);
                const float* nwp = norm_w + g * 256 + 64 * r + 32 * half + 4 * hh;
#pragma unroll
                for (int i4 = 0; i4 < 4; ++i4) { const f32x4 nw = *(const f32x4*)(nwp + 8 * i4);
                    u32x2 w0; w0.x = pk2(y0[4 * i4] * r0 * nw[0], y0[4 * i4 + 1] * r0 * nw[1]); w0.y = pk2(y0[4 * i4 + 2] * r0 * nw[2], y0[4 * i4 + 3] * r0 * nw[3]); if (!dryXB) *(u32x2*)(zr0 + 8 * i4) = w0; else if (g < 4) *(u32x2*)(dryXB + (rowc + l31) * 1024 + g * 256 + 64 * r + 32 * half + 4 * hh + 8 * i4) = w0;
                    u32x2 w1; w1.x = pk2(y1[4 * i4] * r1 * nw[0], y1[4 * i4 + 1] * r1 * nw[1]); w1.y = pk2(y1[4 * i4 + 2] * r1 * nw[2], y1[4 * i4 + 3] * r1 * nw[3]); if (!dryXB) *(u32x2*)(zr1 + 8 * i4) = w1; else if (g < 4) *(u32x2*)(dryXB + (rowc + 32 + l31) * 1024 + g * 256 + 64 * r + 32 * half + 4 * hh + 8 * i4) = w1; }
            }
            { const float dec = fexp2(cumr[63]);
#pragma unroll
              for (int nb = 0; nb < 4; ++nb)
#pragma unroll
                  for (int i = 0; i < 16; ++i) hT[nb][i] *= dec;
              const bf16* xw = Xwt + (64 * r + 32 * half + l31) * 72 + 8 * hh;
#pragma unroll
              for (int ss = 0; ss < 4; ++ss) { const bf16x8 bx = *(const bf16x8*)(xw + 16 * ss);
#pragma unroll
                  for (int nb = 0; nb < 4; ++nb) { const bf16x8 af = *(const bf16x8*)(Bt + (32 * nb + l31) * 72 + 16 * ss + 8 * hh); hT[nb] = MFMA32(af, bx, hT[nb]); } }
            }
            __syncthreads();
        }
        { float* ho = outp + (smp ? O_HS : O_HP) + hoff;
#pragma unroll
          for (int nb = 0; nb < 4; ++nb)
#pragma unroll
              for (int i4 = 0; i4 < 4; ++i4) *(f32x4*)(ho + 32 * nb + 8 * i4) = (f32x4){hT[nb][4 * i4], hT[nb][4 * i4 + 1], hT[nb][4 * i4 + 2], hT[nb][4 * i4 + 3]};
          }
    }
}
__global__ void __launch_bounds__(512, 2) fwd_megakernel(Args a) {
    extern __shared__ __attribute__((aligned(16))) unsigned char lds[];
    cg::grid_group grid = cg::this_grid();
    Frame F; F.lds = lds; F.tid = threadIdx.x; F.lane = F.tid & 63; F.wave = __builtin_amdgcn_readfirstlane(F.tid >> 6); F.G = gridDim.x; F.bid = blockIdx.x;
    PG8_LAS unsigned char* glds = (PG8_LAS unsigned char*)lds;
    {
        int z = 0; asm volatile("" : "+s"(z));
        unsigned* bw = (unsigned*)AIN(24);
        if (blockIdx.x == 0) for (int i = threadIdx.x; i < XCD_BAR_WORDS; i += 512) __hip_atomic_store(bw + i, 0u, __ATOMIC_RELAXED, __HIP_MEMORY_SCOPE_AGENT);
        volatile LAS unsigned* st = (volatile LAS unsigned*)(glds + (LDS_BYTES - 16));
        if (threadIdx.x < 2) st[threadIdx.x] = 0u;
        __syncthreads();
        grid.sync();
        (void)xcd_barrier_post(bw, st);
    }
#ifndef REP_IN
#define REP_IN 1
#endif
#ifndef REP_ATT
#define REP_ATT 1
#endif
#ifndef REP_UP
#define REP_UP 1
#endif
#ifndef REP_CONV
#define REP_CONV 1
#endif
#ifndef REP_SYNC
#define REP_SYNC 1
#endif
    for (int ph = a.ph_lo; ph < a.ph_hi; ++ph) {
      const int sub_ = ph & 7; if (sub_ == 4 || (sub_ == 7 && ph != 31)) continue; const int nrep = sub_ == 0 ? REP_CONV : sub_ == 1 ? REP_IN : (sub_ == 2 && !((ph >> 3) & 1)) ? REP_ATT : sub_ == 5 ? REP_UP : 1;
      for (int rep = 0; rep < nrep; ++rep) {
        { int t_ = threadIdx.x; asm volatile("" : "+v"(t_)); F.tid = t_; F.lane = t_ & 63; F.wave = __builtin_amdgcn_readfirstlane(t_ >> 6); }
        int z = 0; asm volatile("" : "+s"(z));
        unsigned char* ws = (unsigned char*)AIN(24);
        bf16* WA = (bf16*)(ws + WS_WA); bf16* WB = (bf16*)(ws + WS_WB); bf16* WUP = (bf16*)(ws + WS_WUP); bf16* WDN = (bf16*)(ws + WS_WDN);
        bf16* XB = (bf16*)(ws + WS_XB); float* DT = (float*)(ws + WS_DT); bf16* BIG = (bf16*)(ws + WS_BIG);
        bf16* OB = (bf16*)(ws + WS_O); bf16* CK = (bf16*)(ws + WS_CK); bf16* CV = (bf16*)(ws + WS_CV);
        float* X = (float*)AIN(23);
        float* ST0 = (float*)(ws + WS_ST0); float* ST1 = (float*)(ws + WS_ST1);
        const int L = ph >> 3, sub = ph & 7, li = L >> 1; const bool ssm = (L & 1);
        if (sub == 0) {
#ifndef NO_CONV
 convert_phase(F, a, z, L);
#endif
 }
        else if (sub == 1) {
#if !defined(ONLY_SUB) || ONLY_SUB == 1
            pg8::StaticOrder S;
            if (!ssm) { pg8::Gemm g{XB, WA, M, 3072, D, D}; S.init(M, 3072, F.G, F.bid); pg8::EpiQKV E{BIG, X, li, L > 0 ? ST0 : (const float*)nullptr, (const float*)(ws + WS_CSA), (const float*)(ws + WS_BWA), (float*)(ws + WS_MR0), (PG8_LAS float*)(glds + 131072 + 8192)};
                pg8::gemm_phase<pg8::EpiQKV, pg8::StaticOrder, true, true>(glds, g, S, E); }
            else { pg8::Gemm g{XB, WA, M, NPROJ_PAD, D, D}; S.init(M, NPROJ_PAD, F.G, F.bid); pg8::EpiSsmIn E{BIG, DT, ST0, (const float*)(ws + WS_CSA), (const float*)(ws + WS_BWA), (float*)(ws + WS_MR0), (PG8_LAS float*)(glds + 131072 + 8192)};
                pg8::gemm_phase<pg8::EpiSsmIn, pg8::StaticOrder, true, true>(glds, g, S, E); }
#endif
        } else if (sub == 2) {
#ifndef NO_ATTN
            if (!ssm) attn_phase(F, AIN(7) + (size_t)li * 16 * 513, BIG, CK, CV, OB);
#endif
#ifndef NO_SSD
#ifdef PROBE_SSD
            if (ssm) for (int pass = 0; pass < 2; ++pass) { ssd_phase(F, a, z, li, BIG, DT, pass == 0 ? XB : nullptr);
                if (pass == 0) { XcdBarrier xb_; xb_.bar = (unsigned*)AIN(24); xb_.x = xb_xcc_id(); xb_.st = (volatile LAS unsigned*)(glds + (LDS_BYTES - 16)); xcd_barrier(xb_); } }
#else
            if (ssm) ssd_phase(F, a, z, li, BIG, DT, nullptr);
#endif
#endif
        } else if (sub == 3) {
#if !defined(ONLY_SUB) || ONLY_SUB == 3
            pg8::StaticOrder S; S.init(M, D, F.G, F.bid); pg8::EpiResid E{XB, L > 0 ? (const float*)(ws + WS_MR0) : (const float*)nullptr, AIN(21) + (L > 0 ? L - 1 : 0) * D, AIN(22) + (L > 0 ? L - 1 : 0) * D, ST1, (PG8_LAS float*)(glds + 131072)};
#ifdef PROBE_S3
            { pg8::Gemm g0 = ssm ? pg8::Gemm{BIG, WB, M, D, 2048, LDP} : pg8::Gemm{OB, WB, M, D, D, D};
              pg8::EpiBf16Plain E0{ssm ? BIG + 2048 : BIG, ssm ? LDP : D, 0, (const float*)nullptr, (const float*)nullptr, (const float*)nullptr, (float*)nullptr, (PG8_LAS float*)(glds + 131072 + 8192)};
              pg8::gemm_phase<pg8::EpiBf16Plain, pg8::StaticOrder, true, true>(glds, g0, S, E0);
              XcdBarrier xb_; xb_.bar = (unsigned*)AIN(24); xb_.x = xb_xcc_id(); xb_.st = (volatile LAS unsigned*)(glds + (LDS_BYTES - 16)); xcd_barrier(xb_); }
#endif
            if (!ssm) { pg8::Gemm g{OB, WB, M, D, D, D}; pg8::gemm_phase<pg8::EpiResid, pg8::StaticOrder, true, true>(glds, g, S, E); }
            else { pg8::Gemm g{BIG, WB, M, D, 2048, LDP}; pg8::gemm_phase<pg8::EpiResid, pg8::StaticOrder, true, true>(glds, g, S, E); }
#endif
        } else if (sub == 4) ln_phase(F, X, XB, AIN(17) + L * D, AIN(18) + L * D);
        else if (sub == 5) {
#if !defined(ONLY_SUB) || ONLY_SUB == 5
 pg8::Gemm g{XB, WUP, M, DFF, D, D}; pg8::StaticOrder S; S.init(M, DFF, F.G, F.bid); pg8::EpiBf16Plain E{BIG, DFF, 1, ST1, (const float*)(ws + WS_CSU), (const float*)(ws + WS_BWU), (float*)(ws + WS_MR1), (PG8_LAS float*)(glds + 131072 + 8192)};
            pg8::gemm_phase<pg8::EpiBf16Plain, pg8::StaticOrder, true, true>(glds, g, S, E);
#endif
 }
        else if (sub == 6) {
#if !defined(ONLY_SUB) || ONLY_SUB == 6
 pg8::Gemm g{BIG, WDN, M, D, DFF, DFF}; pg8::StaticOrder S; S.init(M, D, F.G, F.bid);
#ifdef PROBE_DN
            { pg8::EpiBf16Plain E0{(bf16*)(ws + WS_CK), D, 0, (const float*)nullptr, (const float*)nullptr, (const float*)nullptr, (float*)nullptr, (PG8_LAS float*)(glds + 131072 + 8192)};
              pg8::gemm_phase<pg8::EpiBf16Plain, pg8::StaticOrder, true, true>(glds, g, S, E0);
              XcdBarrier xb_; xb_.bar = (unsigned*)AIN(24); xb_.x = xb_xcc_id(); xb_.st = (volatile LAS unsigned*)(glds + (LDS_BYTES - 16)); xcd_barrier(xb_); }
#endif
 pg8::EpiResid E{XB, (const float*)(ws + WS_MR1), AIN(17) + L * D, AIN(18) + L * D, ST0, (PG8_LAS float*)(glds + 131072)};
            pg8::gemm_phase<pg8::EpiResid, pg8::StaticOrder, true, true>(glds, g, S, E);
#endif
 }
        else ln_phase(F, X, XB, AIN(21) + L * D, AIN(22) + L * D);
        if (ph + 1 < a.ph_hi || rep + 1 < nrep) { for (int s_ = 0; s_ < REP_SYNC; ++s_) { XcdBarrier xb_; xb_.bar = (unsigned*)AIN(24); xb_.x = xb_xcc_id(); xb_.st = (volatile LAS unsigned*)(glds + (LDS_BYTES - 16)); xcd_barrier(xb_); } }
      }
    }
}

extern "C" void kernel_launch(void* const* d_in, const int* in_sizes, int n_in, void* d_out, int out_size, void* d_ws, size_t ws_size, hipStream_t stream) {
    static int grid = 0;
    if (grid == 0) {
        if (n_in != 23 || ws_size < WS_END2) { fprintf(stderr, "kernel_launch: need 23 inputs and %zu bytes of workspace, got %d and %zu\n", (size_t)WS_END2, n_in, ws_size); grid = -1; return; }
        int dev = 0, cus = 0, per_cu = 0;
        hipGetDevice(&dev); hipDeviceGetAttribute(&cus, hipDeviceAttributeMultiprocessorCount, dev);
        if (hipFuncSetAttribute((const void*)fwd_megakernel, hipFuncAttributeMaxDynamicSharedMemorySize, LDS_BYTES) != hipSuccess) { fprintf(stderr, "kernel_launch: hipFuncSetAttribute failed\n"); grid = -1; return; }
        if (hipOccupancyMaxActiveBlocksPerMultiprocessor(&per_cu, (const void*)fwd_megakernel, 512, LDS_BYTES) != hipSuccess || per_cu < 1) per_cu = 1;
        (void)hipGetLastError();
        grid = cus * per_cu;
    }
    if (grid < 0) return;
    Args a{};
    for (int i = 0; i < 23; ++i) a.in[i] = (const float*)d_in[i];
    a.in[23] = (const float*)d_out; a.in[24] = (const float*)d_ws; a.ph_lo = 0; a.ph_hi = 32;
    void* args[] = {&a};
    hipError_t e = hipLaunchCooperativeKernel((const void*)fwd_megakernel, dim3(grid), dim3(512), args, LDS_BYTES, stream);
    if (e != hipSuccess) fprintf(stderr, "cooperative launch failed: %s (grid %d)\n", hipGetErrorString(e), grid);
}
```

Baseline: 10.97 ms.

## Stage Q/K through LDS in band attention, map batches to XCDs, trim epilogue loads

The band-attention phase now loads K and Q rows with coalesced row-major reads and stages them in LDS, reading MFMA fragments back from LDS instead of issuing strided per-lane global loads. It also remaps work items so each batch stays on one XCD, and replaces the per-element clamped relative-bias lookup with a contiguous pointer for most chunks. The row-norm epilogue loads its column scale and bias vectors once per tile into LDS rather than once per lane. Smaller changes remove the repetition and warm-up loops and derive thread ids from wave and lane intrinsics. In exchange the kernel uses more LDS and adds barriers, and it now requires the grid size to be a multiple of 8.

```diff
diff --git a/kernel.hip b/kernel.hip
--- a/kernel.hip
+++ b/kernel.hip
@@ -3,6 +3,7 @@
 #include <cstdio>
 #include <cstdint>
 namespace cg = cooperative_groups;
+__device__ __forceinline__ int lane_id_() { return (int)__builtin_amdgcn_mbcnt_hi(~0u, __builtin_amdgcn_mbcnt_lo(~0u, 0u)); }
 namespace pg8 {
 #define PG8_LAS __attribute__((address_space(3)))
 typedef unsigned short bf16_t;
@@ -34,8 +35,8 @@
 __device__ __forceinline__ unsigned cvt_pk_bf16(float lo, float hi) { unsigned r; asm volatile("v_cvt_pk_bf16_f32 %0, %1, %2" : "=v"(r) : "v"(lo), "v"(hi)); return r; }
 typedef float f32x2 __attribute__((ext_vector_type(2)));
 template <class Epi, class Sched, bool ALIGN_EPI = false, bool SP2 = false>
-__device__ __forceinline__ void gemm_phase(PG8_LAS unsigned char* lds, const Gemm g, const Sched& S, const Epi& E) {
-    int tid_ = threadIdx.x; asm volatile("" : "+v"(tid_));
+__device__ __forceinline__ void gemm_phase(PG8_LAS unsigned char* lds, const Gemm g, const Sched& S, const Epi& E, const int wave_id) {
+    int tid_ = wave_id * 64 + lane_id_(); asm volatile("" : "+v"(tid_));
     const int tid = tid_, wid = __builtin_amdgcn_readfirstlane(tid >> 6), lane = tid & 63, wr = wid >> 2, wc = wid & 3, fr = lane & 15, fq = lane >> 4;
     const int K = g.K, nt = K / BK;
     unsigned voffA[2], voffB[2];
@@ -210,12 +211,15 @@
             const f32x2_t mrv = {mean, 1.0f / sqrtf(var + LN_EPS)};
             *(PG8_LAS f32x2_t*)(T + 2 * tid) = mrv;
             if (mr_out && u.pn == 0) *(f32x2_t*)(mr_out + 2 * (unsigned)(u.pm * BM + tid)) = mrv; }
-        const int cb = u.pn * BM + wc * 32 + 8 * fq;
+        PG8_LAS float* CB = T + 1024;
+        if (tid >= 256 && tid < 320) { const int t4 = 4 * (tid - 256); const f32x4 cc = *(const f32x4*)(cs + u.pn * BM + t4), bb = *(const f32x4*)(bw + u.pn * BM + t4);
+            *(PG8_LAS f32x4*)(CB + t4) = cc; *(PG8_LAS f32x4*)(CB + 256 + t4) = bb; }
+        asm volatile("s_waitcnt lgkmcnt(0)" ::: "memory"); __builtin_amdgcn_s_barrier(); asm volatile("" ::: "memory");
+        const int cl = wc * 32 + 8 * fq;
 #pragma unroll
         for (int bj = 0; bj < 2; ++bj)
 #pragma unroll
-            for (int n = 0; n < 2; ++n) { c[bj][n] = *(const f32x4*)(cs + cb + bj * HALF + 4 * n); b[bj][n] = *(const f32x4*)(bw + cb + bj * HALF + 4 * n); }
-        asm volatile("s_waitcnt lgkmcnt(0)" ::: "memory"); __builtin_amdgcn_s_barrier(); asm volatile("" ::: "memory");
+            for (int n = 0; n < 2; ++n) { c[bj][n] = *(const PG8_LAS f32x4*)(CB + cl + bj * HALF + 4 * n); b[bj][n] = *(const PG8_LAS f32x4*)(CB + 256 + cl + bj * HALF + 4 * n); }
 #pragma unroll
         for (int ai = 0; ai < 2; ++ai)
 #pragma unroll
@@ -295,7 +299,7 @@
     }
 };
 struct EpiResid {
-    static constexpr bool PERM = true, AFTER_DRAIN = false, HAS_PF = false, HAS_WARM = true;
+    static constexpr bool PERM = true, AFTER_DRAIN = false, HAS_PF = false, HAS_WARM = false;
     __device__ __forceinline__ void warm(const Unit& u, int wid, int lane, PG8_LAS unsigned char* dummy) const {
 #pragma unroll
         for (int i = 0; i < 2; ++i) { const int line = wid * 128 + i * 64 + lane, row = line >> 2, seg = line & 3;
@@ -368,6 +372,7 @@
     if ((++_sp & 255u) == 0u) { if (xb_ld(&(bar)[XB_TMO])) break; if (_sp > XB_SPIN_CAP) { atomicAdd(&(bar)[XB_TMO], 1u); break; } } } } while (0)
 
 struct XcdBarrier {
+    int w0;
     unsigned* bar; unsigned x;
     volatile LAS unsigned* st;
 };
@@ -394,7 +399,7 @@
 __device__ __forceinline__ void xcd_barrier(const XcdBarrier& b) {
     asm volatile("s_waitcnt vmcnt(0)" ::: "memory");
     __syncthreads();
-    if (threadIdx.x == 0) {
+    if (b.w0 == 0 && lane_id_() == 0) {
         unsigned* bar = b.bar;
         __builtin_amdgcn_s_waitcnt(0);
         unsigned nloc = b.st[0], nx = b.st[1];
@@ -514,55 +519,90 @@
     float* tbl = (float*)F.lds;
     for (int i = F.tid; i < 16 * 513; i += 512) tbl[i] = relb[i] * LOG2E;
     __syncthreads();
-    unsigned char* vt = F.lds + 36864 + F.wave * 9216;
+    LAS unsigned char* const vtl = (LAS unsigned char*)F.lds + 32896 + F.wave * 9216;
+    LAS unsigned char* const qtl = (LAS unsigned char*)F.lds + 106624 + F.wave * 4608;
     const int lane = F.lane, l31 = lane & 31, hh = lane >> 5;
     const int i16 = lane & 15, q4 = i16 >> 2, p4 = i16 & 3, dblk = (lane >> 4) & 1;
     const int gw = F.bid * 8 + F.wave, NGW = F.G * 8;
     constexpr int NITEM = (32 * 32 + 32) * 32;
     constexpr float C2 = 0.125f * LOG2E;
-    for (int it = gw; it < NITEM; it += NGW) {
-        const bool smp = it >= 32768;
-        const int r = smp ? it - 32768 : it;
-        const int qh = r & 1, h = (r >> 1) & 15, c = smp ? 0 : (r >> 5) & 31, b = smp ? (r >> 5) : (r >> 10);
+    const int xw = (F.bid >> 3) * 8 + F.wave, xn = (F.G >> 3) * 8, xcd = F.bid & 7;
+    for (int jt = xw; jt < NITEM / 8; jt += xn) {
+        int lq_ = lane; asm volatile("" : "+v"(lq_));
+        LAS unsigned char* const wbase = vtl + (((lq_ >> 3) * 72 + 8 * (lq_ & 7)) * 2);
+        LAS unsigned char* const fbase = vtl + (((lq_ & 31) * 72 + 8 * (lq_ >> 5)) * 2);
+        LAS unsigned char* const qbase = qtl + (((lq_ & 31) * 72 + 8 * (lq_ >> 5)) * 2);
+        LAS unsigned char* const tbase = vtl + (((4 * (lq_ >> 5) + ((lq_ & 15) >> 2)) * 72 + 16 * ((lq_ >> 4) & 1) + 4 * (lq_ & 3)) * 2);
+        const bool smp = jt >= 4096; const int r = smp ? jt - 4096 : jt;
+        const int qh = r & 1, c = smp ? 0 : (r >> 1) & 31, h = smp ? (r >> 1) & 15 : (r >> 6) & 15, b = xcd + 8 * (smp ? (r >> 5) : (r >> 10));
         const size_t qrow0 = smp ? (size_t)MP + b * 64 + 32 * qh : (size_t)b * 2048 + 64 * c + 32 * qh;
-        bf16x8 qf[4];
-#pragma unroll
-        for (int ks = 0; ks < 4; ++ks) qf[ks] = *(const bf16x8*)(QKV + (qrow0 + l31) * 3072 + h * 64 + 16 * ks + 8 * hh);
+        { bf16x8 qr[4];
+#pragma unroll
+          for (int i = 0; i < 4; ++i) qr[i] = *(const bf16x8*)(QKV + (qrow0 + 8 * i + (lane >> 3)) * 3072 + h * 64 + 8 * (lane & 7));
+#pragma unroll
+          for (int i = 0; i < 4; ++i) *(LAS bf16x8*)(qtl + ((8 * i + (lane >> 3)) * 72 + 8 * (lane & 7)) * 2) = qr[i]; }
+        asm volatile("" ::: "memory");
         f32x16 o0, o1;
 #pragma unroll
         for (int i = 0; i < 16; ++i) { o0[i] = 0.f; o1[i] = 0.f; }
         float mrun = -1e30f, lsum = 0.f;
         const float* tb = tbl + h * 513;
-        const float cbias = tb[512];
         const int jb0 = smp ? 0 : (c >= 8 ? 0 : 8 - c);
-#define ATT_SRC(jb_, Kp_, Vp_, pitch_) do { \
-            if (!smp) { Kp_ = QKV + ((size_t)b * 2048 + 64 * (c - 8 + (jb_))) * 3072 + 1024 + h * 64; Vp_ = Kp_ + 1024; pitch_ = 3072; } \
-            else if ((jb_) < 8) { Kp_ = CK + ((size_t)b * 512 + 64 * (jb_)) * 1024 + h * 64; Vp_ = CV + ((size_t)b * 512 + 64 * (jb_)) * 1024 + h * 64; pitch_ = 1024; } \
-            else { Kp_ = QKV + ((size_t)MP + b * 64) * 3072 + 1024 + h * 64; Vp_ = Kp_ + 1024; pitch_ = 3072; } } while (0)
-#define ATT_LOAD(kf_, vr_, jb_) do { const bf16 *Kp_, *Vp_; int pitch_; ATT_SRC(jb_, Kp_, Vp_, pitch_); \
-            _Pragma("unroll") for (int rb = 0; rb < 2; ++rb) _Pragma("unroll") for (int ks = 0; ks < 4; ++ks) kf_[rb][ks] = *(const bf16x8*)(Kp_ + (size_t)(32 * rb + l31) * pitch_ + 16 * ks + 8 * hh); \
-            _Pragma("unroll") for (int i = 0; i < 8; ++i) vr_[i] = *(const bf16x8*)(Vp_ + (size_t)(8 * i + (lane >> 3)) * pitch_ + 8 * (lane & 7)); } while (0)
-        bf16x8 kf[2][4], vr[8], kn[2][4], vn[8];
-        ATT_LOAD(kf, vr, jb0);
+        bf16x8 kr[8], vr[8];
+        { const bf16 *K0, *V0; int p0;
+          if (!smp) { K0 = QKV + ((size_t)b * 2048 + 64 * (c - 8 + jb0)) * 3072 + 1024 + h * 64; V0 = K0 + 1024; p0 = 3072; }
+          else { K0 = CK + ((size_t)b * 512) * 1024 + h * 64; V0 = CV + ((size_t)b * 512) * 1024 + h * 64; p0 = 1024; }
+          const unsigned vo_ = ((unsigned)(lane >> 3) * (unsigned)p0 + 8u * (unsigned)(lane & 7)) * 2u;
+#pragma unroll
+          for (int i = 0; i < 8; ++i) { const unsigned o_ = vo_ + (unsigned)i * 16u * (unsigned)p0; kr[i] = *(const bf16x8*)((const char*)K0 + o_); vr[i] = *(const bf16x8*)((const char*)V0 + o_); } }
         for (int jb = jb0; jb <= 8; ++jb) {
-            if (jb < 8) ATT_LOAD(kn, vn, jb + 1);
+            const bf16 *Kp, *Vp; int pitch;
+            if (!smp) { Kp = QKV + ((size_t)b * 2048 + 64 * (c - 8 + jb)) * 3072 + 1024 + h * 64; Vp = Kp + 1024; pitch = 3072; }
+            else if (jb < 8) { Kp = CK + ((size_t)b * 512 + 64 * jb) * 1024 + h * 64; Vp = CV + ((size_t)b * 512 + 64 * jb) * 1024 + h * 64; pitch = 1024; }
+            else { Kp = QKV + ((size_t)MP + b * 64) * 3072 + 1024 + h * 64; Vp = Kp + 1024; pitch = 3072; }
+            bf16x8 kf[2][4];
             asm volatile("" ::: "memory");
 #pragma unroll
-            for (int i = 0; i < 8; ++i) *(bf16x8*)(vt + ((8 * i + (lane >> 3)) * 72 + 8 * (lane & 7)) * 2) = vr[i];
+            for (int i = 0; i < 8; ++i) *(LAS bf16x8*)(wbase + i * 1152) = kr[i];
             asm volatile("" ::: "memory");
+#pragma unroll
+            for (int rb = 0; rb < 2; ++rb)
+#pragma unroll
+                for (int ks = 0; ks < 4; ++ks) kf[rb][ks] = *(const LAS bf16x8*)(fbase + rb * 4608 + ks * 32);
+            asm volatile("" ::: "memory");
+#pragma unroll
+            for (int i = 0; i < 8; ++i) *(LAS bf16x8*)(wbase + i * 1152) = vr[i];
+            asm volatile("" ::: "memory");
+            if (jb < 8) { const bf16 *Kn, *Vn; int pn_;
+                if (!smp) { Kn = Kp + (size_t)64 * 3072; Vn = Vp + (size_t)64 * 3072; pn_ = 3072; }
+                else if (jb < 7) { Kn = Kp + (size_t)64 * 1024; Vn = Vp + (size_t)64 * 1024; pn_ = 1024; }
+                else { Kn = QKV + ((size_t)MP + b * 64) * 3072 + 1024 + h * 64; Vn = Kn + 1024; pn_ = 3072; }
+                const unsigned vo_ = ((unsigned)(lane >> 3) * (unsigned)pn_ + 8u * (unsigned)(lane & 7)) * 2u;
+#pragma unroll
+                for (int i = 0; i < 8; ++i) { const unsigned o_ = vo_ + (unsigned)i * 16u * (unsigned)pn_; kr[i] = *(const bf16x8*)((const char*)Kn + o_); vr[i] = *(const bf16x8*)((const char*)Vn + o_); } }
             f32x16 s0, s1;
 #pragma unroll
             for (int i = 0; i < 16; ++i) { s0[i] = 0.f; s1[i] = 0.f; }
 #pragma unroll
-            for (int ks = 0; ks < 4; ++ks) { s0 = MFMA32(kf[0][ks], qf[ks], s0); s1 = MFMA32(kf[1][ks], qf[ks], s1); }
+            for (int ks = 0; ks < 4; ++ks) { const bf16x8 qf = *(const LAS bf16x8*)(qbase + ks * 32); s0 = MFMA32(kf[0][ks], qf, s0); s1 = MFMA32(kf[1][ks], qf, s1); }
             if (jb <= 3) {
+                const float cbias = tb[512];
 #pragma unroll
                 for (int i = 0; i < 16; ++i) { s0[i] = s0[i] * C2 + cbias; s1[i] = s1[i] * C2 + cbias; }
+            } else if (jb == 4) {
+                const int dbase = 64 * (8 - jb) + 32 * qh + l31 + 256;
+#pragma unroll
+                for (int i = 0; i < 16; ++i) { const int k0 = crow(i, hh); int i0 = dbase - k0; i0 = i0 > 512 ? 512 : i0; s0[i] = s0[i] * C2 + tb[i0]; }
+                asm volatile("" ::: "memory");
+#pragma unroll
+                for (int i = 0; i < 16; ++i) { const int k0 = crow(i, hh); int i1 = dbase - k0 - 32; i1 = i1 > 512 ? 512 : i1; s1[i] = s1[i] * C2 + tb[i1]; }
             } else {
-                const int dbase = 64 * (8 - jb) + 32 * qh + l31 + 256;
-#pragma unroll
-                for (int i = 0; i < 16; ++i) { const int k0 = crow(i, hh); int i0 = dbase - k0, i1 = dbase - k0 - 32; i0 = i0 > 512 ? 512 : i0; i1 = i1 > 512 ? 512 : i1;
-                    s0[i] = s0[i] * C2 + tb[i0]; s1[i] = s1[i] * C2 + tb[i1]; }
+                const float* pb = tb + (64 * (8 - jb) + 32 * qh + l31 + 256 - 4 * hh - 59);
+#pragma unroll
+                for (int i = 0; i < 16; ++i) { const int ci = (i & 3) + 8 * (i >> 2); s0[i] = s0[i] * C2 + pb[59 - ci]; }
+                asm volatile("" ::: "memory");
+#pragma unroll
+                for (int i = 0; i < 16; ++i) { const int ci = (i & 3) + 8 * (i >> 2); s1[i] = s1[i] * C2 + pb[27 - ci]; }
             }
             float mx = s0[0];
 #pragma unroll
@@ -583,26 +623,16 @@
 #pragma unroll
                 for (int s2 = 0; s2 < 2; ++s2) {
                     const bf16x8 pf = pack8(rb ? s1 : s0, s2);
-                    const int k0 = 32 * rb + 16 * s2 + 4 * hh + q4;
 #pragma unroll
                     for (int db = 0; db < 2; ++db) {
-                        const int cb = 32 * db + 16 * dblk + 4 * p4;
-                        const s16x4 lo = __builtin_amdgcn_ds_read_tr16_b64_v4i16((LAS s16x4*)(vt + (k0 * 72 + cb) * 2));
-                        const s16x4 hi = __builtin_amdgcn_ds_read_tr16_b64_v4i16((LAS s16x4*)(vt + ((k0 + 8) * 72 + cb) * 2));
+                        const s16x4 lo = __builtin_amdgcn_ds_read_tr16_b64_v4i16((LAS s16x4*)(tbase + (32 * rb + 16 * s2) * 144 + db * 64));
+                        const s16x4 hi = __builtin_amdgcn_ds_read_tr16_b64_v4i16((LAS s16x4*)(tbase + (32 * rb + 16 * s2 + 8) * 144 + db * 64));
                         const bf16x8 va = __builtin_shufflevector(lo, hi, 0, 1, 2, 3, 4, 5, 6, 7);
                         if (db == 0) o0 = MFMA32(va, pf, o0); else o1 = MFMA32(va, pf, o1);
                     }
                 }
             asm volatile("" ::: "memory");
-#pragma unroll
-            for (int rb = 0; rb < 2; ++rb)
-#pragma unroll
-                for (int ks = 0; ks < 4; ++ks) kf[rb][ks] = kn[rb][ks];
-#pragma unroll
-            for (int i = 0; i < 8; ++i) vr[i] = vn[i];
         }
-#undef ATT_LOAD
-#undef ATT_SRC
         const float inv = 1.0f / (lsum + __shfl_xor(lsum, 32));
         bf16* orow = O + (qrow0 + l31) * D + h * 64 + 4 * hh;
 #pragma unroll
@@ -818,6 +848,7 @@
 __global__ void __launch_bounds__(512, 2) fwd_megakernel(Args a) {
     extern __shared__ __attribute__((aligned(16))) unsigned char lds[];
     cg::grid_group grid = cg::this_grid();
+    const int wv0 = __builtin_amdgcn_readfirstlane((int)threadIdx.x >> 6);
     Frame F; F.lds = lds; F.tid = threadIdx.x; F.lane = F.tid & 63; F.wave = __builtin_amdgcn_readfirstlane(F.tid >> 6); F.G = gridDim.x; F.bid = blockIdx.x;
     PG8_LAS unsigned char* glds = (PG8_LAS unsigned char*)lds;
     {
@@ -846,9 +877,10 @@
 #define REP_SYNC 1
 #endif
     for (int ph = a.ph_lo; ph < a.ph_hi; ++ph) {
-      const int sub_ = ph & 7; if (sub_ == 4 || (sub_ == 7 && ph != 31)) continue; const int nrep = sub_ == 0 ? REP_CONV : sub_ == 1 ? REP_IN : (sub_ == 2 && !((ph >> 3) & 1)) ? REP_ATT : sub_ == 5 ? REP_UP : 1;
-      for (int rep = 0; rep < nrep; ++rep) {
-        { int t_ = threadIdx.x; asm volatile("" : "+v"(t_)); F.tid = t_; F.lane = t_ & 63; F.wave = __builtin_amdgcn_readfirstlane(t_ >> 6); }
+      const int sub_ = ph & 7; if (sub_ == 4 || (sub_ == 7 && ph != 31)) continue;
+      {
+        { int t_ = wv0 * 64 + lane_id_(); asm volatile("" : "+v"(t_)); F.tid = t_; F.lane = t_ & 63; F.wave = wv0; }
+        { int g_ = (int)gridDim.x, b_ = (int)blockIdx.x; asm volatile("" : "+s"(g_), "+s"(b_)); F.G = g_; F.bid = b_; }
         int z = 0; asm volatile("" : "+s"(z));
         unsigned char* ws = (unsigned char*)AIN(24);
         bf16* WA = (bf16*)(ws + WS_WA); bf16* WB = (bf16*)(ws + WS_WB); bf16* WUP = (bf16*)(ws + WS_WUP); bf16* WDN = (bf16*)(ws + WS_WDN);
@@ -866,9 +898,9 @@
 #if !defined(ONLY_SUB) || ONLY_SUB == 1
             pg8::StaticOrder S;
             if (!ssm) { pg8::Gemm g{XB, WA, M, 3072, D, D}; S.init(M, 3072, F.G, F.bid); pg8::EpiQKV E{BIG, X, li, L > 0 ? ST0 : (const float*)nullptr, (const float*)(ws + WS_CSA), (const float*)(ws + WS_BWA), (float*)(ws + WS_MR0), (PG8_LAS float*)(glds + 131072 + 8192)};
-                pg8::gemm_phase<pg8::EpiQKV, pg8::StaticOrder, true, true>(glds, g, S, E); }
+                pg8::gemm_phase<pg8::EpiQKV, pg8::StaticOrder, true, true>(glds, g, S, E, F.wave); }
             else { pg8::Gemm g{XB, WA, M, NPROJ_PAD, D, D}; S.init(M, NPROJ_PAD, F.G, F.bid); pg8::EpiSsmIn E{BIG, DT, ST0, (const float*)(ws + WS_CSA), (const float*)(ws + WS_BWA), (float*)(ws + WS_MR0), (PG8_LAS float*)(glds + 131072 + 8192)};
-                pg8::gemm_phase<pg8::EpiSsmIn, pg8::StaticOrder, true, true>(glds, g, S, E); }
+                pg8::gemm_phase<pg8::EpiSsmIn, pg8::StaticOrder, true, true>(glds, g, S, E, F.wave); }
 #endif
         } else if (sub == 2) {
 #ifndef NO_ATTN
@@ -877,7 +909,7 @@
 #ifndef NO_SSD
 #ifdef PROBE_SSD
             if (ssm) for (int pass = 0; pass < 2; ++pass) { ssd_phase(F, a, z, li, BIG, DT, pass == 0 ? XB : nullptr);
-                if (pass == 0) { XcdBarrier xb_; xb_.bar = (unsigned*)AIN(24); xb_.x = xb_xcc_id(); xb_.st = (volatile LAS unsigned*)(glds + (LDS_BYTES - 16)); xcd_barrier(xb_); } }
+                if (pass == 0) { XcdBarrier xb_; xb_.w0 = F.wave; xb_.bar = (unsigned*)AIN(24); xb_.x = xb_xcc_id(); xb_.st = (volatile LAS unsigned*)(glds + (LDS_BYTES - 16)); xcd_barrier(xb_); } }
 #else
             if (ssm) ssd_phase(F, a, z, li, BIG, DT, nullptr);
 #endif
@@ -888,17 +920,17 @@
 #ifdef PROBE_S3
             { pg8::Gemm g0 = ssm ? pg8::Gemm{BIG, WB, M, D, 2048, LDP} : pg8::Gemm{OB, WB, M, D, D, D};
               pg8::EpiBf16Plain E0{ssm ? BIG + 2048 : BIG, ssm ? LDP : D, 0, (const float*)nullptr, (const float*)nullptr, (const float*)nullptr, (float*)nullptr, (PG8_LAS float*)(glds + 131072 + 8192)};
-              pg8::gemm_phase<pg8::EpiBf16Plain, pg8::StaticOrder, true, true>(glds, g0, S, E0);
-              XcdBarrier xb_; xb_.bar = (unsigned*)AIN(24); xb_.x = xb_xcc_id(); xb_.st = (volatile LAS unsigned*)(glds + (LDS_BYTES - 16)); xcd_barrier(xb_); }
-#endif
-            if (!ssm) { pg8::Gemm g{OB, WB, M, D, D, D}; pg8::gemm_phase<pg8::EpiResid, pg8::StaticOrder, true, true>(glds, g, S, E); }
-            else { pg8::Gemm g{BIG, WB, M, D, 2048, LDP}; pg8::gemm_phase<pg8::EpiResid, pg8::StaticOrder, true, true>(glds, g, S, E); }
+              pg8::gemm_phase<pg8::EpiBf16Plain, pg8::StaticOrder, true, true>(glds, g0, S, E0, F.wave);
+              XcdBarrier xb_; xb_.w0 = F.wave; xb_.bar = (unsigned*)AIN(24); xb_.x = xb_xcc_id(); xb_.st = (volatile LAS unsigned*)(glds + (LDS_BYTES - 16)); xcd_barrier(xb_); }
+#endif
+            if (!ssm) { pg8::Gemm g{OB, WB, M, D, D, D}; pg8::gemm_phase<pg8::EpiResid, pg8::StaticOrder, true, true>(glds, g, S, E, F.wave); }
+            else { pg8::Gemm g{BIG, WB, M, D, 2048, LDP}; pg8::gemm_phase<pg8::EpiResid, pg8::StaticOrder, true, true>(glds, g, S, E, F.wave); }
 #endif
         } else if (sub == 4) ln_phase(F, X, XB, AIN(17) + L * D, AIN(18) + L * D);
         else if (sub == 5) {
 #if !defined(ONLY_SUB) || ONLY_SUB == 5
  pg8::Gemm g{XB, WUP, M, DFF, D, D}; pg8::StaticOrder S; S.init(M, DFF, F.G, F.bid); pg8::EpiBf16Plain E{BIG, DFF, 1, ST1, (const float*)(ws + WS_CSU), (const float*)(ws + WS_BWU), (float*)(ws + WS_MR1), (PG8_LAS float*)(glds + 131072 + 8192)};
-            pg8::gemm_phase<pg8::EpiBf16Plain, pg8::StaticOrder, true, true>(glds, g, S, E);
+            pg8::gemm_phase<pg8::EpiBf16Plain, pg8::StaticOrder, true, true>(glds, g, S, E, F.wave);
 #endif
  }
         else if (sub == 6) {
@@ -906,15 +938,15 @@
  pg8::Gemm g{BIG, WDN, M, D, DFF, DFF}; pg8::StaticOrder S; S.init(M, D, F.G, F.bid);
 #ifdef PROBE_DN
             { pg8::EpiBf16Plain E0{(bf16*)(ws + WS_CK), D, 0, (const float*)nullptr, (const float*)nullptr, (const float*)nullptr, (float*)nullptr, (PG8_LAS float*)(glds + 131072 + 8192)};
-              pg8::gemm_phase<pg8::EpiBf16Plain, pg8::StaticOrder, true, true>(glds, g, S, E0);
-              XcdBarrier xb_; xb_.bar = (unsigned*)AIN(24); xb_.x = xb_xcc_id(); xb_.st = (volatile LAS unsigned*)(glds + (LDS_BYTES - 16)); xcd_barrier(xb_); }
+              pg8::gemm_phase<pg8::EpiBf16Plain, pg8::StaticOrder, true, true>(glds, g, S, E0, F.wave);
+              XcdBarrier xb_; xb_.w0 = F.wave; xb_.bar = (unsigned*)AIN(24); xb_.x = xb_xcc_id(); xb_.st = (volatile LAS unsigned*)(glds + (LDS_BYTES - 16)); xcd_barrier(xb_); }
 #endif
  pg8::EpiResid E{XB, (const float*)(ws + WS_MR1), AIN(17) + L * D, AIN(18) + L * D, ST0, (PG8_LAS float*)(glds + 131072)};
-            pg8::gemm_phase<pg8::EpiResid, pg8::StaticOrder, true, true>(glds, g, S, E);
+            pg8::gemm_phase<pg8::EpiResid, pg8::StaticOrder, true, true>(glds, g, S, E, F.wave);
 #endif
  }
         else ln_phase(F, X, XB, AIN(21) + L * D, AIN(22) + L * D);
-        if (ph + 1 < a.ph_hi || rep + 1 < nrep) { for (int s_ = 0; s_ < REP_SYNC; ++s_) { XcdBarrier xb_; xb_.bar = (unsigned*)AIN(24); xb_.x = xb_xcc_id(); xb_.st = (volatile LAS unsigned*)(glds + (LDS_BYTES - 16)); xcd_barrier(xb_); } }
+        if (ph + 1 < a.ph_hi) { XcdBarrier xb_; xb_.w0 = F.wave; xb_.bar = (unsigned*)AIN(24); xb_.x = xb_xcc_id(); xb_.st = (volatile LAS unsigned*)(glds + (LDS_BYTES - 16)); xcd_barrier(xb_); }
       }
     }
 }
@@ -929,6 +961,7 @@
         if (hipOccupancyMaxActiveBlocksPerMultiprocessor(&per_cu, (const void*)fwd_megakernel, 512, LDS_BYTES) != hipSuccess || per_cu < 1) per_cu = 1;
         (void)hipGetLastError();
         grid = cus * per_cu;
+        if (grid % 8 != 0) { fprintf(stderr, "kernel_launch: grid %d is not a multiple of 8\n", grid); grid = -1; return; }
     }
     if (grid < 0) return;
     Args a{};
```

New measurement: 10.59 ms. -3.5%, faster.
